# Kernel optimization log

Measured on AMD Instinct MI355X. Metric: run time of the kernel, lower is better.

## Reference

```python
"""Hybrid diffusion / flow-matching backbone: one inference step serving two request groups with shared weights.

Each trunk layer is a single pre-RMSNorm, adaLN-modulated mixer sub-layer with three parallel token mixers fed by
one combined input projection:
  A) 2-D neighbourhood attention over the latent grid (8 x 16 clamped window, learned per-head 2-D relative bias),
  B) chunked spatial-gating MLP (gMLP SGU over 128-position chunks, one 128x128 matrix per channel group),
  C) multi-head latent attention (low-rank compressed KV, decoupled rotary key with 2-D axial rotary on latents).
Each branch output is multiplied by its SiLU gate path, projected to D_MODEL, merged with per-channel sigmoid gates,
then passed through one output projection and added to the residual with the adaLN gate.
Context tokens form an un-noised prefix (modulated by c_ctx, reading only context); latent tokens read context + latents.

Inputs:
  x_prompt        (BATCH, SEQ, D_MODEL)          context tokens of new requests (group i)
  x_sample        (DEC_BATCH, DEC_SEQ, D_MODEL)  noisy latent tokens (group ii), grid rows = DEC_SEQ // GRID_W
  cache_na_k      (DEC_BATCH, DEPTH, PAST_LEN, NA_HEADS, NA_HEAD_DIM)  cached context keys of mixer A
  cache_na_v      (DEC_BATCH, DEPTH, PAST_LEN, NA_HEADS, NA_HEAD_DIM)  cached context values of mixer A
  cache_mla_ckv   (DEC_BATCH, DEPTH, PAST_LEN, MLA_KV_LORA)            cached normalised compressed KV of mixer C
  cache_mla_krope (DEC_BATCH, DEPTH, PAST_LEN, MLA_ROPE)               cached (position-free) decoupled rotary keys
  c               (DEC_BATCH, D_MODEL)  conditioning vectors; c_ctx (D_MODEL,) context modulation vector; weights.
Outputs (tuple):
  y_prompt        (BATCH, SEQ, D_MODEL)
  y_sample        (DEC_BATCH, DEC_SEQ, D_MODEL)
  state_na_k      (BATCH, DEPTH, SEQ, NA_HEADS, NA_HEAD_DIM)
  state_na_v      (BATCH, DEPTH, SEQ, NA_HEADS, NA_HEAD_DIM)
  state_mla_ckv   (BATCH, DEPTH, SEQ, MLA_KV_LORA)
  state_mla_krope (BATCH, DEPTH, SEQ, MLA_ROPE)
"""
import jax, jax.numpy as jnp
from jax import lax
import numpy as np

D_MODEL = 1024
BATCH = 32
SEQ = 256
DEPTH = 2
DEC_BATCH = 8
DEC_SEQ = 1024
PAST_LEN = 256

GRID_W = 64
BRANCH_WIDTH = D_MODEL // 2
N_BRANCH = 3
NA_HEADS = 8
NA_HEAD_DIM = BRANCH_WIDTH // NA_HEADS
NA_WIDTH = NA_HEADS * NA_HEAD_DIM
NA_WIN_H_MAX = 8
NA_WIN_W = 16
NA_QCOL_BLOCK = 16
NA_KCOL_BLOCK = NA_QCOL_BLOCK + NA_WIN_W
SGU_GROUPS = 4
SGU_CHUNK = 128
SGU_WIDTH = BRANCH_WIDTH
SGU_GROUP_DIM = SGU_WIDTH // SGU_GROUPS
MLA_HEADS = 8
MLA_NOPE = 64
MLA_ROPE = 32
MLA_V = BRANCH_WIDTH // MLA_HEADS
MLA_WIDTH = MLA_HEADS * MLA_V
MLA_Q_LORA = 384
MLA_KV_LORA = 256
ROPE_THETA = 10000.0
Q_BLOCK = 128
IN_COLS = 4 * NA_WIDTH + 3 * SGU_WIDTH + MLA_Q_LORA + MLA_KV_LORA + MLA_ROPE + MLA_WIDTH + N_BRANCH * D_MODEL
EPS = 1e-6
NEG_INF = -1e30


def _rmsnorm(x, g):
    xf = x.astype(jnp.float32)
    y = xf * lax.rsqrt(jnp.mean(xf * xf, axis=-1, keepdims=True) + EPS)
    return (y * g.astype(jnp.float32)).astype(x.dtype)


def _layernorm(x):
    xf = x.astype(jnp.float32)
    mu = jnp.mean(xf, axis=-1, keepdims=True)
    var = jnp.mean(jnp.square(xf - mu), axis=-1, keepdims=True)
    return ((xf - mu) * lax.rsqrt(var + EPS)).astype(x.dtype)


def _modulation(cond, w_mod, b_mod):
    m = jnp.einsum('...d,de->...e', jax.nn.silu(cond), w_mod) + b_mod
    return jnp.split(m, 3, axis=-1)


def _split_cols(p):
    sizes = (NA_WIDTH,) * 4 + (SGU_WIDTH,) * 3 + (MLA_Q_LORA, MLA_KV_LORA, MLA_ROPE, MLA_WIDTH, N_BRANCH * D_MODEL)
    return jnp.split(p, np.cumsum(sizes)[:-1].tolist(), axis=-1)


def _pre_mixer(x, shift, scale, norm_g, w_in):
    h = _rmsnorm(x, norm_g) * (1 + scale) + shift
    return _split_cols(jnp.einsum('bnd,de->bne', h, w_in))


def _axial_rope(n_tokens):
    pos = jnp.arange(n_tokens, dtype=jnp.int32)
    row = (pos // GRID_W).astype(jnp.float32)
    col = (pos % GRID_W).astype(jnp.float32)
    n_freq = MLA_ROPE // 4
    inv = ROPE_THETA ** (-jnp.arange(n_freq, dtype=jnp.float32) / n_freq)
    ang = jnp.concatenate([row[:, None] * inv, col[:, None] * inv], axis=-1)
    return jnp.cos(ang), jnp.sin(ang)


def _rope(x, cos, sin):
    x1, x2 = jnp.split(x.astype(jnp.float32), 2, axis=-1)
    return jnp.concatenate([x1 * cos - x2 * sin, x1 * sin + x2 * cos], axis=-1).astype(x.dtype)


def _over_query_blocks(fn, q):
    B, N = q.shape[:2]
    qb = jnp.moveaxis(q.reshape((B, N // Q_BLOCK, Q_BLOCK) + q.shape[2:]), 1, 0)
    o = lax.map(fn, qb)
    return jnp.moveaxis(o, 0, 1).reshape((B, N) + o.shape[3:])


def _context_attention(q, k, v):
    scale = q.shape[-1] ** -0.5

    def block(qi):
        s = jnp.einsum('bqhd,bmhd->bhqm', qi, k).astype(jnp.float32) * scale
        p = jax.nn.softmax(s, axis=-1).astype(v.dtype)
        return jnp.einsum('bhqm,bmhd->bqhd', p, v)

    o = _over_query_blocks(block, q)
    return o.reshape(o.shape[0], o.shape[1], -1)


def _na_latent_attention(q, k, v, k_ctx, v_ctx, rpb):
    B, N, H, dh = q.shape
    rows = N // GRID_W
    wh = min(NA_WIN_H_MAX, rows)
    n_cb = GRID_W // NA_QCOL_BLOCK
    r = np.arange(rows)
    row_idx = np.clip(r - wh // 2, 0, rows - wh)[:, None] + np.arange(wh)[None, :]
    qcol = np.arange(GRID_W).reshape(n_cb, NA_QCOL_BLOCK)
    col_idx = np.clip(qcol[:, 0] - NA_WIN_W // 2, 0, GRID_W - NA_KCOL_BLOCK)[:, None] + np.arange(NA_KCOL_BLOCK)[None, :]
    win_lo = np.clip(qcol - NA_WIN_W // 2, 0, GRID_W - NA_WIN_W)
    in_win = (col_idx[:, None, :] >= win_lo[:, :, None]) & (col_idx[:, None, :] < win_lo[:, :, None] + NA_WIN_W)
    rel_r = row_idx - r[:, None] + NA_WIN_H_MAX - 1
    rel_c = np.clip(col_idx[:, None, :] - qcol[:, :, None] + NA_WIN_W - 1, 0, 2 * NA_WIN_W - 2)
    bias = rpb.astype(jnp.float32)[:, rel_r[:, None, None, :, None], rel_c[None, :, :, None, :]]
    bias = jnp.where(in_win[None, None, :, :, None, :], bias, NEG_INF)
    qb = q.reshape(B, rows, n_cb, NA_QCOL_BLOCK, H, dh)
    gather_r = row_idx[:, :, None, None]
    gather_c = col_idx[None, None, :, :]
    kg = k.reshape(B, rows, GRID_W, H, dh)[:, gather_r, gather_c]
    vg = v.reshape(B, rows, GRID_W, H, dh)[:, gather_r, gather_c]
    scale = dh ** -0.5
    s_loc = jnp.einsum('brjqhd,brwjkhd->bhrjqwk', qb, kg).astype(jnp.float32) * scale + bias
    s_ctx = jnp.einsum('brjqhd,bmhd->bhrjqm', qb, k_ctx).astype(jnp.float32) * scale
    n_loc = wh * NA_KCOL_BLOCK
    s = jnp.concatenate([s_loc.reshape(B, H, rows, n_cb, NA_QCOL_BLOCK, n_loc), s_ctx], axis=-1)
    p = jax.nn.softmax(s, axis=-1).astype(v.dtype)
    p_loc = p[..., :n_loc].reshape(B, H, rows, n_cb, NA_QCOL_BLOCK, wh, NA_KCOL_BLOCK)
    p_ctx = p[..., n_loc:]
    o = jnp.einsum('bhrjqwk,brwjkhd->brjqhd', p_loc, vg) + jnp.einsum('bhrjqm,bmhd->brjqhd', p_ctx, v_ctx)
    return o.reshape(B, N, H * dh)


def _sgu(u, v, w_s, b_s):
    B, N, _ = u.shape
    nc = N // SGU_CHUNK
    u = jax.nn.gelu(u)
    v = _layernorm(jax.nn.gelu(v))
    vg = v.reshape(B, nc, SGU_CHUNK, SGU_GROUPS, SGU_GROUP_DIM)
    mixed = jnp.einsum('gpq,bnqgc->bnpgc', w_s, vg) + b_s.T[:, :, None]
    return u * mixed.reshape(B, N, SGU_WIDTH)


def _mla_q(dq, q_norm, w_uq):
    B, N, _ = dq.shape
    q = jnp.einsum('bnr,re->bne', _rmsnorm(dq, q_norm), w_uq)
    return q.reshape(B, N, MLA_HEADS, MLA_NOPE + MLA_ROPE)


def _mla_expand(c_kv, w_ukv):
    B, L, _ = c_kv.shape
    kv = jnp.einsum('blr,re->ble', c_kv, w_ukv).reshape(B, L, MLA_HEADS, MLA_NOPE + MLA_V)
    return kv[..., :MLA_NOPE], kv[..., MLA_NOPE:]


def _mla_attention(q, k_nope, k_rope, v):
    scale = (MLA_NOPE + MLA_ROPE) ** -0.5

    def block(qi):
        s = (jnp.einsum('bqhd,bmhd->bhqm', qi[..., :MLA_NOPE], k_nope)
             + jnp.einsum('bqhr,bmr->bhqm', qi[..., MLA_NOPE:], k_rope)).astype(jnp.float32) * scale
        p = jax.nn.softmax(s, axis=-1).astype(v.dtype)
        return jnp.einsum('bhqm,bmhd->bqhd', p, v)

    o = _over_query_blocks(block, q)
    return o.reshape(o.shape[0], o.shape[1], MLA_WIDTH)


def _merge(ys, zs, merge_logits, w_branch, w_out):
    B, N, _ = merge_logits.shape
    gated = jnp.stack([y * jax.nn.silu(z) for y, z in zip(ys, zs)], axis=2)
    branch = jnp.einsum('bnkw,kwd->bnkd', gated, w_branch)
    gates = jax.nn.sigmoid(merge_logits).reshape(B, N, N_BRANCH, D_MODEL)
    merged = jnp.sum(gates * branch, axis=2)
    return jnp.einsum('bnd,de->bne', merged, w_out)


def _context_layer(x, c_ctx, lp):
    norm_g, w_mod, b_mod, w_in, na_rpb, sgu_w, sgu_b, q_norm, w_uq, kv_norm, w_ukv, w_branch, w_out = lp
    shift, scale, gate = _modulation(c_ctx, w_mod, b_mod)
    na_q, na_k, na_v, na_z, su, sv, sz, dq, dkv, kr, mz, mg = _pre_mixer(x, shift, scale, norm_g, w_in)
    B, L, _ = x.shape
    hs = (B, L, NA_HEADS, NA_HEAD_DIM)
    k_c, v_c = na_k.reshape(hs), na_v.reshape(hs)
    y_na = _context_attention(na_q.reshape(hs), k_c, v_c)
    y_sgu = _sgu(su, sv, sgu_w, sgu_b)
    q = _mla_q(dq, q_norm, w_uq)
    ckv = _rmsnorm(dkv, kv_norm)
    k_nope, v = _mla_expand(ckv, w_ukv)
    y_mla = _mla_attention(q, k_nope, kr, v)
    out = _merge((y_na, y_sgu, y_mla), (na_z, sz, mz), mg, w_branch, w_out)
    return x + gate * out, k_c, v_c, ckv, kr


def _latent_layer(x, c, k_ctx, v_ctx, ckv_ctx, kr_ctx, cos, sin, lp):
    norm_g, w_mod, b_mod, w_in, na_rpb, sgu_w, sgu_b, q_norm, w_uq, kv_norm, w_ukv, w_branch, w_out = lp
    shift, scale, gate = (m[:, None, :] for m in _modulation(c, w_mod, b_mod))
    na_q, na_k, na_v, na_z, su, sv, sz, dq, dkv, kr, mz, mg = _pre_mixer(x, shift, scale, norm_g, w_in)
    B, N, _ = x.shape
    hs = (B, N, NA_HEADS, NA_HEAD_DIM)
    y_na = _na_latent_attention(na_q.reshape(hs), na_k.reshape(hs), na_v.reshape(hs), k_ctx, v_ctx, na_rpb)
    y_sgu = _sgu(su, sv, sgu_w, sgu_b)
    q = _mla_q(dq, q_norm, w_uq)
    q = jnp.concatenate([q[..., :MLA_NOPE], _rope(q[..., MLA_NOPE:], cos[:, None, :], sin[:, None, :])], axis=-1)
    ckv_all = jnp.concatenate([ckv_ctx, _rmsnorm(dkv, kv_norm)], axis=1)
    kr_all = jnp.concatenate([kr_ctx, _rope(kr, cos, sin)], axis=1)
    k_nope, v = _mla_expand(ckv_all, w_ukv)
    y_mla = _mla_attention(q, k_nope, kr_all, v)
    out = _merge((y_na, y_sgu, y_mla), (na_z, sz, mz), mg, w_branch, w_out)
    return x + gate * out


def setup_inputs(seed: int = 0) -> dict:
    key = jax.random.key(seed)
    ks = jax.random.split(key, 24)
    f32 = jnp.float32

    def nrm(k, shape, s):
        return jax.random.normal(k, shape, f32) * s

    return {
        'x_prompt': nrm(ks[0], (BATCH, SEQ, D_MODEL), 1.0),
        'x_sample': nrm(ks[1], (DEC_BATCH, DEC_SEQ, D_MODEL), 1.0),
        'cache_na_k': nrm(ks[2], (DEC_BATCH, DEPTH, PAST_LEN, NA_HEADS, NA_HEAD_DIM), 1.0),
        'cache_na_v': nrm(ks[3], (DEC_BATCH, DEPTH, PAST_LEN, NA_HEADS, NA_HEAD_DIM), 1.0),
        'cache_mla_ckv': nrm(ks[4], (DEC_BATCH, DEPTH, PAST_LEN, MLA_KV_LORA), 1.0),
        'cache_mla_krope': nrm(ks[5], (DEC_BATCH, DEPTH, PAST_LEN, MLA_ROPE), 1.0),
        'c': nrm(ks[6], (DEC_BATCH, D_MODEL), 1.0),
        'c_ctx': nrm(ks[7], (D_MODEL,), 1.0),
        'norm_g': 1.0 + nrm(ks[8], (DEPTH, D_MODEL), 0.02),
        'w_mod': nrm(ks[9], (DEPTH, D_MODEL, 3 * D_MODEL), D_MODEL ** -0.5),
        'b_mod': nrm(ks[10], (DEPTH, 3 * D_MODEL), 0.02),
        'w_in': nrm(ks[11], (DEPTH, D_MODEL, IN_COLS), D_MODEL ** -0.5),
        'na_rpb': nrm(ks[12], (DEPTH, NA_HEADS, 2 * NA_WIN_H_MAX - 1, 2 * NA_WIN_W - 1), 0.1),
        'sgu_w': nrm(ks[13], (DEPTH, SGU_GROUPS, SGU_CHUNK, SGU_CHUNK), SGU_CHUNK ** -0.5),
        'sgu_b': nrm(ks[14], (DEPTH, SGU_GROUPS, SGU_CHUNK), 0.02),
        'mla_q_norm': 1.0 + nrm(ks[15], (DEPTH, MLA_Q_LORA), 0.02),
        'mla_w_uq': nrm(ks[16], (DEPTH, MLA_Q_LORA, MLA_HEADS * (MLA_NOPE + MLA_ROPE)), MLA_Q_LORA ** -0.5),
        'mla_kv_norm': 1.0 + nrm(ks[17], (DEPTH, MLA_KV_LORA), 0.02),
        'mla_w_ukv': nrm(ks[18], (DEPTH, MLA_KV_LORA, MLA_HEADS * (MLA_NOPE + MLA_V)), MLA_KV_LORA ** -0.5),
        'w_branch': nrm(ks[19], (DEPTH, N_BRANCH, BRANCH_WIDTH, D_MODEL), BRANCH_WIDTH ** -0.5),
        'w_out': nrm(ks[20], (DEPTH, D_MODEL, D_MODEL), D_MODEL ** -0.5),
        'final_norm_g': 1.0 + nrm(ks[21], (D_MODEL,), 0.02),
    }


def reference(x_prompt, x_sample, cache_na_k, cache_na_v, cache_mla_ckv, cache_mla_krope, c, c_ctx,
              norm_g, w_mod, b_mod, w_in, na_rpb, sgu_w, sgu_b, mla_q_norm, mla_w_uq, mla_kv_norm,
              mla_w_ukv, w_branch, w_out, final_norm_g):
    xp = x_prompt
    xs = x_sample
    cos, sin = _axial_rope(x_sample.shape[1])
    ks_, vs_, ckvs_, krs_ = [], [], [], []
    for l in range(DEPTH):
        lp = (norm_g[l], w_mod[l], b_mod[l], w_in[l], na_rpb[l], sgu_w[l], sgu_b[l], mla_q_norm[l],
              mla_w_uq[l], mla_kv_norm[l], mla_w_ukv[l], w_branch[l], w_out[l])
        xp, k_c, v_c, ckv_c, kr_c = _context_layer(xp, c_ctx, lp)
        ks_.append(k_c)
        vs_.append(v_c)
        ckvs_.append(ckv_c)
        krs_.append(kr_c)
        xs = _latent_layer(xs, c, cache_na_k[:, l], cache_na_v[:, l], cache_mla_ckv[:, l],
                           cache_mla_krope[:, l], cos, sin, lp)
    y_prompt = _rmsnorm(xp, final_norm_g)
    y_sample = _rmsnorm(xs, final_norm_g)
    state_na_k = jnp.stack(ks_, axis=1)
    state_na_v = jnp.stack(vs_, axis=1)
    state_mla_ckv = jnp.stack(ckvs_, axis=1)
    state_mla_krope = jnp.stack(krs_, axis=1)
    return (y_prompt, y_sample, state_na_k, state_na_v, state_mla_ckv, state_mla_krope)
```

## Files before the change

kernel.hip:

```cpp
#include <hip/hip_runtime.h>
#include <hip/hip_cooperative_groups.h>
#include <cstdio>
namespace cg = cooperative_groups;

#ifndef PROBE_DUP
#define PROBE_DUP -1
#endif
#ifndef PROBE_DUP2
#define PROBE_DUP2 -1
#endif
#ifndef PROBE_SYNC
#define PROBE_SYNC 0
#endif
#ifndef ATT_REP
#define ATT_REP 1
#endif
#ifndef USE_COOP
#define USE_COOP 1
#endif

typedef unsigned short u16;
typedef __attribute__((ext_vector_type(8))) __bf16 bf16x8;
typedef __attribute__((ext_vector_type(16))) float f32x16;
#define DEV __device__ __forceinline__
__device__ __forceinline__ int tid_opaque() { int t = threadIdx.x; asm volatile("" : "+v"(t)); return t; }
#define TIDX tid_

constexpr size_t A256(size_t x) { return (x + 255) & ~(size_t)255; }
constexpr size_t O_WIN = 0;
constexpr size_t O_WUQ = O_WIN + A256(2ull * 7936 * 1024 * 2);
constexpr size_t O_WUKV = O_WUQ + A256(2ull * 768 * 384 * 2);
constexpr size_t O_WBR = O_WUKV + A256(2ull * 1024 * 256 * 2);
constexpr size_t O_WOUT = O_WBR + A256(2ull * 3 * 1024 * 512 * 2);
constexpr size_t O_SGUW = O_WOUT + A256(2ull * 1024 * 1024 * 2);
constexpr size_t O_KC = O_SGUW + A256(2ull * 4 * 128 * 128 * 2);
constexpr size_t O_VTC = O_KC + A256(2ull * 8 * 256 * 512 * 2);
constexpr size_t O_MOD = O_VTC + A256(2ull * 8 * 256 * 512 * 2);
constexpr size_t O_H = O_MOD + A256(2ull * 9 * 3072 * 4);
constexpr size_t O_QNA = O_H + A256(8192ull * 1024 * 2);
constexpr size_t O_KNA = O_QNA + A256(8192ull * 512 * 2);
constexpr size_t O_VTNA = O_KNA + A256(8192ull * 512 * 2);
constexpr size_t O_ZA = O_VTNA + A256(8192ull * 512 * 2);
constexpr size_t O_ZB = O_ZA + A256(8192ull * 512 * 2);
constexpr size_t O_ZC = O_ZB + A256(8192ull * 512 * 2);
constexpr size_t O_GU = O_ZC + A256(8192ull * 512 * 2);
constexpr size_t O_GVT = O_GU + A256(8192ull * 512 * 2);
constexpr size_t O_DQ = O_GVT + A256(8192ull * 512 * 2);
constexpr size_t O_DKV = O_DQ + A256(8192ull * 384 * 2);
constexpr size_t O_KRF = O_DKV + A256(8192ull * 256 * 2);
constexpr size_t O_GATES = O_KRF + A256(8192ull * 32 * 4);
constexpr size_t O_CKV = O_GATES + A256(8192ull * 3072 * 2);
constexpr size_t O_KR = O_CKV + A256(10240ull * 256 * 2);
constexpr size_t O_KNOPE = O_KR + A256(10240ull * 32 * 2);
constexpr size_t O_VTM = O_KNOPE + A256(10240ull * 512 * 2);
constexpr size_t O_END = O_VTM + A256(10240ull * 512 * 2);
constexpr size_t O_BAR = O_END;
constexpr size_t BAR_BYTES = 16384;
static_assert(O_BAR + BAR_BYTES <= 256ull * 1024 * 1024, "workspace too large");

constexpr size_t OUT_Y = 0;
constexpr size_t OUT_SK = 16777216;
constexpr size_t OUT_SV = 25165824;
constexpr size_t OUT_CKV = 33554432;
constexpr size_t OUT_SKR = 37748736;

struct Params {
  const float *x_prompt, *x_sample, *cache_na_k, *cache_na_v, *cache_ckv, *cache_kr, *c, *c_ctx;
  const float *norm_g, *w_mod, *b_mod, *w_in, *na_rpb, *sgu_w, *sgu_b, *q_norm, *w_uq, *kv_norm, *w_ukv, *w_branch, *w_out, *final_g;
  float* out;
  char* ws;
};

DEV u16 f2bf(float f) { unsigned u = __float_as_uint(f); u += 0x7fffu + ((u >> 16) & 1u); return (u16)(u >> 16); }
DEV float bf2f(u16 h) { return __uint_as_float(((unsigned)h) << 16); }
typedef __attribute__((ext_vector_type(2))) __bf16 bf16x2;
DEV unsigned pack2(float a, float b) { bf16x2 v; v[0] = (__bf16)a; v[1] = (__bf16)b; return __builtin_bit_cast(unsigned, v); }
DEV void st4bf(u16* p, float a, float b, float c, float d) { uint2 v; v.x = pack2(a, b); v.y = pack2(c, d); *(uint2*)p = v; }
DEV void ld4bf(const u16* p, float& a, float& b, float& c, float& d) {
  uint2 v = *(const uint2*)p;
  a = __uint_as_float(v.x << 16); b = __uint_as_float(v.x & 0xffff0000u);
  c = __uint_as_float(v.y << 16); d = __uint_as_float(v.y & 0xffff0000u);
}
DEV float wave_sum(float v) {
#pragma unroll
  for (int o = 32; o > 0; o >>= 1) v += __shfl_xor(v, o);
  return v;
}
DEV float sigmoid_f(float x) { return 1.f / (1.f + __expf(-x)); }
DEV float silu_f(float x) { return x / (1.f + __expf(-x)); }
DEV float gelu_f(float x) { float u = 0.7978845608028654f * (x + 0.044715f * x * x * x); return x / (1.f + __expf(-2.f * u)); }

DEV void gemm_mainloop(const u16* P, int ldp, const u16* Q, int ldq, int K, char* smem, f32x16 (&acc)[2][2], const int tid_) {
  const int t = TIDX, lane = t & 63, w = t >> 6, wm = w >> 1, wn = w & 1;
  const int lr = t >> 3, ch = t & 7;
  const u16* pg = P + (size_t)lr * ldp + ch * 8;
  const u16* qg = Q + (size_t)lr * ldq + ch * 8;
  const size_t sp = (size_t)32 * ldp, sq = (size_t)32 * ldq;
  const int soff = lr * 128 + ((ch ^ ((t >> 4) & 7)) << 4);
  const int sw = (lane >> 1) & 7;
  const int prow = (wm * 64 + (lane & 31)) * 128;
  const int qrow = (wn * 64 + (lane & 31)) * 128;
  uint4 p0, p1, p2, p3, q0, q1, q2, q3;
#define GLOAD(k0) do { p0 = *(const uint4*)(pg + (k0)); p1 = *(const uint4*)(pg + sp + (k0)); p2 = *(const uint4*)(pg + 2 * sp + (k0)); p3 = *(const uint4*)(pg + 3 * sp + (k0)); \
                       q0 = *(const uint4*)(qg + (k0)); q1 = *(const uint4*)(qg + sq + (k0)); q2 = *(const uint4*)(qg + 2 * sq + (k0)); q3 = *(const uint4*)(qg + 3 * sq + (k0)); } while (0)
#define SWRITE(base) do { char* b_ = (base) + soff; *(uint4*)(b_) = p0; *(uint4*)(b_ + 4096) = p1; *(uint4*)(b_ + 8192) = p2; *(uint4*)(b_ + 12288) = p3; \
                          *(uint4*)(b_ + 16384) = q0; *(uint4*)(b_ + 20480) = q1; *(uint4*)(b_ + 24576) = q2; *(uint4*)(b_ + 28672) = q3; } while (0)
  GLOAD(0);
  SWRITE(smem);
  __syncthreads();
  const int nk = K >> 6;
  for (int kt = 0; kt < nk; kt++) {
    const int k0 = min(kt + 1, nk - 1) << 6;
    GLOAD(k0);
    asm volatile("" ::: "memory"); __builtin_amdgcn_sched_barrier(0);
    const char* bP = smem + (kt & 1) * 32768;
    const char* bQ = bP + 16384;
#pragma unroll
    for (int s = 0; s < 4; s++) {
      const int co = ((s * 2 + (lane >> 5)) ^ sw) << 4;
      const bf16x8 pf0 = *(const bf16x8*)(bP + prow + co), pf1 = *(const bf16x8*)(bP + prow + 4096 + co);
      const bf16x8 qf0 = *(const bf16x8*)(bQ + qrow + co), qf1 = *(const bf16x8*)(bQ + qrow + 4096 + co);
      acc[0][0] = __builtin_amdgcn_mfma_f32_32x32x16_bf16(qf0, pf0, acc[0][0], 0, 0, 0);
      acc[0][1] = __builtin_amdgcn_mfma_f32_32x32x16_bf16(qf1, pf0, acc[0][1], 0, 0, 0);
      acc[1][0] = __builtin_amdgcn_mfma_f32_32x32x16_bf16(qf0, pf1, acc[1][0], 0, 0, 0);
      acc[1][1] = __builtin_amdgcn_mfma_f32_32x32x16_bf16(qf1, pf1, acc[1][1], 0, 0, 0);
    }
    asm volatile("" ::: "memory"); __builtin_amdgcn_sched_barrier(0);
    SWRITE(smem + ((kt + 1) & 1) * 32768);
    __syncthreads();
  }
#undef GLOAD
#undef SWRITE
}

DEV void gemm_mainloop64(const u16* P, int ldp, const u16* Q, int ldq, int K, char* smem, f32x16 (&acc)[2], const int tid_) {
  const int t = TIDX, lane = t & 63, w = t >> 6, wm = w >> 1, wn = w & 1;
  const int lr = t >> 3, ch = t & 7;
  const u16* pg = P + (size_t)lr * ldp + ch * 8;
  const u16* qg = Q + (size_t)lr * ldq + ch * 8;
  const size_t sp = (size_t)32 * ldp, sq = (size_t)32 * ldq;
  const int soff = lr * 128 + ((ch ^ ((t >> 4) & 7)) << 4);
  const int sw = (lane >> 1) & 7;
  const int prow = (wm * 32 + (lane & 31)) * 128;
  const int qrow = (wn * 64 + (lane & 31)) * 128;
  uint4 p0, p1, q0, q1, q2, q3;
#define GLOAD(k0) do { p0 = *(const uint4*)(pg + (k0)); p1 = *(const uint4*)(pg + sp + (k0)); \
                       q0 = *(const uint4*)(qg + (k0)); q1 = *(const uint4*)(qg + sq + (k0)); q2 = *(const uint4*)(qg + 2 * sq + (k0)); q3 = *(const uint4*)(qg + 3 * sq + (k0)); } while (0)
#define SWRITE(base) do { char* b_ = (base) + soff; *(uint4*)(b_) = p0; *(uint4*)(b_ + 4096) = p1; \
                          *(uint4*)(b_ + 16384) = q0; *(uint4*)(b_ + 20480) = q1; *(uint4*)(b_ + 24576) = q2; *(uint4*)(b_ + 28672) = q3; } while (0)
  GLOAD(0);
  SWRITE(smem);
  __syncthreads();
  const int nk = K >> 6;
  for (int kt = 0; kt < nk; kt++) {
    const int k0 = min(kt + 1, nk - 1) << 6;
    GLOAD(k0);
    asm volatile("" ::: "memory"); __builtin_amdgcn_sched_barrier(0);
    const char* bP = smem + (kt & 1) * 32768;
    const char* bQ = bP + 16384;
#pragma unroll
    for (int s = 0; s < 4; s++) {
      const int co = ((s * 2 + (lane >> 5)) ^ sw) << 4;
      const bf16x8 pf0 = *(const bf16x8*)(bP + prow + co);
      const bf16x8 qf0 = *(const bf16x8*)(bQ + qrow + co), qf1 = *(const bf16x8*)(bQ + qrow + 4096 + co);
      acc[0] = __builtin_amdgcn_mfma_f32_32x32x16_bf16(qf0, pf0, acc[0], 0, 0, 0);
      acc[1] = __builtin_amdgcn_mfma_f32_32x32x16_bf16(qf1, pf0, acc[1], 0, 0, 0);
    }
    asm volatile("" ::: "memory"); __builtin_amdgcn_sched_barrier(0);
    SWRITE(smem + ((kt + 1) & 1) * 32768);
    __syncthreads();
  }
#undef GLOAD
#undef SWRITE
}

DEV void acc_zero(f32x16 (&acc)[2][2]) {
#pragma unroll
  for (int a = 0; a < 2; a++)
#pragma unroll
    for (int b = 0; b < 2; b++)
#pragma unroll
      for (int r = 0; r < 16; r++) acc[a][b][r] = 0.f;
}

template <class F>
DEV void epi_foreach(const f32x16 (&acc)[2][2], const int tid_, F f) {
  const int lane = TIDX & 63, w = TIDX >> 6, wm = w >> 1, wn = w & 1;
#pragma unroll
  for (int a = 0; a < 2; a++)
#pragma unroll
    for (int b = 0; b < 2; b++)
#pragma unroll
      for (int rg = 0; rg < 4; rg++) {
        const int i = wm * 64 + a * 32 + (lane & 31);
        const int j = wn * 64 + b * 32 + rg * 8 + (lane >> 5) * 4;
        f(i, j, acc[a][b][rg * 4 + 0], acc[a][b][rg * 4 + 1], acc[a][b][rg * 4 + 2], acc[a][b][rg * 4 + 3]);
      }
}

DEV void tile_map(int li, int MPX, int xcd, int& m, int& n) {
  const int g = MPX * 8;
  const int ng = li / g, wv = li % g;
  m = xcd * MPX + (wv % MPX);
  n = ng * 8 + (wv / MPX);
}

DEV void tconv_tile(const float* __restrict__ src, int ldsrc, int k0, int n0, u16* __restrict__ dst, int lddst, int drow0, float* tile, const int tid_) {
  const int t = TIDX;
  {
    const int n = t & 31, kk = t >> 5;
#pragma unroll
    for (int p = 0; p < 8; p++) {
      const int k = kk + p * 8;
      tile[k * 33 + n] = src[(size_t)(k0 + k) * ldsrc + n0 + n];
    }
  }
  __syncthreads();
  {
    const int k = t & 63, nn = t >> 6;
#pragma unroll
    for (int p = 0; p < 8; p++) {
      const int n2 = nn + p * 4;
      dst[(size_t)(drow0 + n2) * lddst + k0 + k] = f2bf(tile[k * 33 + n2]);
    }
  }
  __syncthreads();
}

DEV void phase_prep(const Params& p, char* smem, const int tid_) {
  const int t = TIDX;
  constexpr int N_MOD = 192;
  constexpr int T_IN = 3920, T_UQ = 144, T_UKV = 128, T_BR = 768, T_OUT = 512, T_CV = 512;
  constexpr int T_L = T_IN + T_UQ + T_UKV + T_BR + T_OUT + T_CV;
  constexpr int N_TC = 2 * T_L;
  constexpr int N_SG = 64, N_KC = 1024;
  constexpr int TOTAL = N_MOD + N_TC + N_SG + N_KC;
  float* MOD = (float*)(p.ws + O_MOD);
  for (int item = blockIdx.x; item < TOTAL; item += gridDim.x) {
    if (item < N_MOD) {
      const int l = item / 96, e0 = (item % 96) * 32;
      float* sc = (float*)smem;
      for (int idx = t; idx < 9216; idx += 256) {
        const int c9 = idx >> 10, d = idx & 1023;
        const float v = (c9 == 0) ? p.c_ctx[d] : p.c[(c9 - 1) * 1024 + d];
        sc[idx] = silu_f(v);
      }
      __syncthreads();
      const int col = t & 31, slab = t >> 5;
      float a[9];
#pragma unroll
      for (int c9 = 0; c9 < 9; c9++) a[c9] = 0.f;
      const float* wp = p.w_mod + ((size_t)l * 1024 + slab * 128) * 3072 + e0 + col;
#pragma unroll 4
      for (int dd = 0; dd < 128; dd++) {
        const float wv = wp[(size_t)dd * 3072];
        const int d = slab * 128 + dd;
#pragma unroll
        for (int c9 = 0; c9 < 9; c9++) a[c9] += sc[c9 * 1024 + d] * wv;
      }
      float* red = sc + 9216;
#pragma unroll
      for (int c9 = 0; c9 < 9; c9++) red[(slab * 9 + c9) * 32 + col] = a[c9];
      __syncthreads();
      for (int idx = t; idx < 288; idx += 256) {
        const int c9 = idx >> 5, cc = idx & 31;
        float sum = 0.f;
#pragma unroll
        for (int sl = 0; sl < 8; sl++) sum += red[(sl * 9 + c9) * 32 + cc];
        MOD[(l * 9 + c9) * 3072 + e0 + cc] = sum + p.b_mod[l * 3072 + e0 + cc];
      }
      __syncthreads();
    } else if (item < N_MOD + N_TC) {
      const int ti = item - N_MOD;
      const int l = ti / T_L;
      int r = ti % T_L;
      const float* src; u16* dst; int ldsrc, lddst, k0, n0, drow;
      if (r < T_IN) {
        const int nt = r >> 4, kt = r & 15;
        src = p.w_in + (size_t)l * 1024 * 7840; ldsrc = 7840; k0 = kt * 64; n0 = nt * 32;
        dst = (u16*)(p.ws + O_WIN) + (size_t)l * 7936 * 1024; lddst = 1024;
        drow = (n0 < 4224) ? n0 : (n0 == 4224 ? 7808 : n0 - 32);
      } else if ((r -= T_IN) < T_UQ) {
        const int nt = r / 6, kt = r % 6;
        src = p.w_uq + (size_t)l * 384 * 768; ldsrc = 768; k0 = kt * 64; n0 = nt * 32;
        dst = (u16*)(p.ws + O_WUQ) + (size_t)l * 768 * 384; lddst = 384; drow = n0;
      } else if ((r -= T_UQ) < T_UKV) {
        const int nt = r >> 2, kt = r & 3;
        src = p.w_ukv + (size_t)l * 256 * 1024; ldsrc = 1024; k0 = kt * 64; n0 = nt * 32;
        dst = (u16*)(p.ws + O_WUKV) + (size_t)l * 1024 * 256; lddst = 256;
        const int hh = n0 >> 7, jj = n0 & 127;
        drow = (jj < 64) ? (hh * 64 + jj) : (512 + hh * 64 + jj - 64);
      } else if ((r -= T_UKV) < T_BR) {
        const int kb = r >> 8, r2 = r & 255;
        const int nt = r2 >> 3, kt = r2 & 7;
        src = p.w_branch + (size_t)(l * 3 + kb) * 512 * 1024; ldsrc = 1024; k0 = kt * 64; n0 = nt * 32;
        dst = (u16*)(p.ws + O_WBR) + (size_t)(l * 3 + kb) * 1024 * 512; lddst = 512; drow = n0;
      } else if ((r -= T_BR) < T_OUT) {
        const int nt = r >> 4, kt = r & 15;
        src = p.w_out + (size_t)l * 1024 * 1024; ldsrc = 1024; k0 = kt * 64; n0 = nt * 32;
        dst = (u16*)(p.ws + O_WOUT) + (size_t)l * 1024 * 1024; lddst = 1024; drow = n0;
      } else {
        r -= T_OUT;
        const int b = r >> 6, r2 = r & 63;
        const int nt = r2 >> 2, kt = r2 & 3;
        src = p.cache_na_v + (size_t)(b * 2 + l) * 256 * 512; ldsrc = 512; k0 = kt * 64; n0 = nt * 32;
        dst = (u16*)(p.ws + O_VTC) + (size_t)(l * 8 + b) * 512 * 256; lddst = 256; drow = n0;
      }
      tconv_tile(src, ldsrc, k0, n0, dst, lddst, drow, (float*)smem, tid_);
    } else if (item < N_MOD + N_TC + N_SG) {
      const int it = item - N_MOD - N_TC;
      const size_t e = (size_t)it * 2048 + t * 8;
      const float4 a = *(const float4*)(p.sgu_w + e), b = *(const float4*)(p.sgu_w + e + 4);
      u16* d = (u16*)(p.ws + O_SGUW) + e;
      st4bf(d, a.x, a.y, a.z, a.w); st4bf(d + 4, b.x, b.y, b.z, b.w);
    } else {
      const int it = item - N_MOD - N_TC - N_SG;
      const size_t e = (size_t)it * 2048 + t * 8;
      const int l = (int)(e >> 20), b = (int)(e >> 17) & 7; const size_t rest = e & 131071;
      const float* s = p.cache_na_k + ((size_t)(b * 2 + l) << 17) + rest;
      const float4 a = *(const float4*)s, bb = *(const float4*)(s + 4);
      u16* d = (u16*)(p.ws + O_KC) + e;
      st4bf(d, a.x, a.y, a.z, a.w); st4bf(d + 4, bb.x, bb.y, bb.z, bb.w);
    }
  }
}

DEV const float* xrow_in(const Params& p, int l, int s, int tl) {
  if (l == 0) return (s == 0 ? p.x_prompt : p.x_sample) + (size_t)tl * 1024;
  return p.out + OUT_Y + (size_t)s * 8388608 + (size_t)tl * 1024;
}
DEV int cond_idx(int s, int tl) { return s == 0 ? 0 : 1 + (tl >> 10); }

DEV void phase_h(const Params& p, int l, int s, const int tid_) {
  const int lane = TIDX & 63, wave = TIDX >> 6;
  u16* H = (u16*)(p.ws + O_H);
  const float* MOD = (const float*)(p.ws + O_MOD);
  for (int item = blockIdx.x; item < 2048; item += gridDim.x) {
    const int tl = item * 4 + wave;
    const float* x = xrow_in(p, l, s, tl);
    const float* mod = MOD + (size_t)(l * 9 + cond_idx(s, tl)) * 3072;
    float4 v[4];
    float ss = 0.f;
#pragma unroll
    for (int i = 0; i < 4; i++) {
      v[i] = *(const float4*)(x + i * 256 + lane * 4);
      ss += v[i].x * v[i].x + v[i].y * v[i].y + v[i].z * v[i].z + v[i].w * v[i].w;
    }
    ss = wave_sum(ss);
    const float rstd = rsqrtf(ss * (1.f / 1024.f) + 1e-6f);
#pragma unroll
    for (int i = 0; i < 4; i++) {
      const int col = i * 256 + lane * 4;
      const float4 g = *(const float4*)(p.norm_g + l * 1024 + col);
      const float4 sh = *(const float4*)(mod + col);
      const float4 sc = *(const float4*)(mod + 1024 + col);
      st4bf(H + (size_t)tl * 1024 + col, v[i].x * rstd * g.x * (1.f + sc.x) + sh.x, v[i].y * rstd * g.y * (1.f + sc.y) + sh.y,
            v[i].z * rstd * g.z * (1.f + sc.z) + sh.z, v[i].w * rstd * g.w * (1.f + sc.w) + sh.w);
    }
  }
}

DEV void phase_in(const Params& p, int l, int s, char* smem, const int tid_) {
  const int xcd = blockIdx.x & 7, lb = blockIdx.x >> 3, nb = gridDim.x >> 3;
  const u16* H = (const u16*)(p.ws + O_H);
  const u16* W = (const u16*)(p.ws + O_WIN) + (size_t)l * 7936 * 1024;
  u16* QNA = (u16*)(p.ws + O_QNA); u16* KNA = (u16*)(p.ws + O_KNA); u16* VTNA = (u16*)(p.ws + O_VTNA);
  u16* ZA = (u16*)(p.ws + O_ZA); u16* ZB = (u16*)(p.ws + O_ZB); u16* ZC = (u16*)(p.ws + O_ZC);
  u16* GU = (u16*)(p.ws + O_GU); u16* GVT = (u16*)(p.ws + O_GVT);
  u16* DQ = (u16*)(p.ws + O_DQ); u16* DKV = (u16*)(p.ws + O_DKV); float* KRF = (float*)(p.ws + O_KRF);
  u16* GATES = (u16*)(p.ws + O_GATES);
  float* out = p.out;
  for (int li = lb; li < 8 * 62; li += nb) {
    int m, n;
    tile_map(li, 8, xcd, m, n);
    const int m0 = m * 128, n0 = n * 128;
    const bool swapped = (n >= 8 && n < 12) || (n >= 20 && n < 24);
    const u16* Hm = H + (size_t)m0 * 1024;
    const u16* Wn = W + (size_t)n0 * 1024;
    f32x16 acc[2][2];
    acc_zero(acc);
    gemm_mainloop(swapped ? Wn : Hm, 1024, swapped ? Hm : Wn, 1024, 1024, smem, acc, tid_);
    if (n < 4) {
      epi_foreach(acc, tid_, [&](int i, int j, float v0, float v1, float v2, float v3) {
        st4bf(QNA + (size_t)(m0 + i) * 512 + n0 + j, v0, v1, v2, v3);
      });
    } else if (n < 8) {
      epi_foreach(acc, tid_, [&](int i, int j, float v0, float v1, float v2, float v3) {
        const int T = m0 + i, col = n0 - 512 + j;
        st4bf(KNA + (size_t)T * 512 + col, v0, v1, v2, v3);
        if (s == 0) {
          const int b = T >> 8, sq = T & 255;
          *(float4*)(out + OUT_SK + ((size_t)(b * 2 + l) * 256 + sq) * 512 + col) = make_float4(v0, v1, v2, v3);
        }
      });
    } else if (n < 12) {
      epi_foreach(acc, tid_, [&](int i, int j, float v0, float v1, float v2, float v3) {
        const int dva = n0 - 1024 + i, tok = m0 + j;
        if (s == 0) {
          const int b = tok >> 8, sq = tok & 255;
          st4bf(VTNA + ((size_t)(b * 512 + dva)) * 256 + sq, v0, v1, v2, v3);
          float* o = out + OUT_SV + ((size_t)(b * 2 + l) * 256 + sq) * 512 + dva;
          o[0] = v0; o[512] = v1; o[1024] = v2; o[1536] = v3;
        } else {
          const int b = tok >> 10, nn = tok & 1023;
          st4bf(VTNA + ((size_t)(b * 512 + dva)) * 1024 + nn, v0, v1, v2, v3);
        }
      });
    } else if (n < 16) {
      epi_foreach(acc, tid_, [&](int i, int j, float v0, float v1, float v2, float v3) {
        st4bf(ZA + (size_t)(m0 + i) * 512 + n0 - 1536 + j, silu_f(v0), silu_f(v1), silu_f(v2), silu_f(v3));
      });
    } else if (n < 20) {
      epi_foreach(acc, tid_, [&](int i, int j, float v0, float v1, float v2, float v3) {
        st4bf(GU + (size_t)(m0 + i) * 512 + n0 - 2048 + j, gelu_f(v0), gelu_f(v1), gelu_f(v2), gelu_f(v3));
      });
    } else if (n < 24) {
      epi_foreach(acc, tid_, [&](int i, int j, float v0, float v1, float v2, float v3) {
        const int c = n0 - 2560 + i, tok = m0 + j;
        const int chunk = tok >> 7, q = tok & 127;
        st4bf(GVT + ((size_t)chunk * 512 + c) * 128 + q, gelu_f(v0), gelu_f(v1), gelu_f(v2), gelu_f(v3));
      });
    } else if (n < 28) {
      epi_foreach(acc, tid_, [&](int i, int j, float v0, float v1, float v2, float v3) {
        st4bf(ZB + (size_t)(m0 + i) * 512 + n0 - 3072 + j, silu_f(v0), silu_f(v1), silu_f(v2), silu_f(v3));
      });
    } else if (n < 31) {
      epi_foreach(acc, tid_, [&](int i, int j, float v0, float v1, float v2, float v3) {
        st4bf(DQ + (size_t)(m0 + i) * 384 + n0 - 3584 + j, v0, v1, v2, v3);
      });
    } else if (n < 33) {
      epi_foreach(acc, tid_, [&](int i, int j, float v0, float v1, float v2, float v3) {
        st4bf(DKV + (size_t)(m0 + i) * 256 + n0 - 3968 + j, v0, v1, v2, v3);
      });
    } else if (n < 37) {
      epi_foreach(acc, tid_, [&](int i, int j, float v0, float v1, float v2, float v3) {
        st4bf(ZC + (size_t)(m0 + i) * 512 + n0 - 4224 + j, silu_f(v0), silu_f(v1), silu_f(v2), silu_f(v3));
      });
    } else if (n < 61) {
      epi_foreach(acc, tid_, [&](int i, int j, float v0, float v1, float v2, float v3) {
        st4bf(GATES + (size_t)(m0 + i) * 3072 + n0 - 4736 + j, sigmoid_f(v0), sigmoid_f(v1), sigmoid_f(v2), sigmoid_f(v3));
      });
    } else {
      epi_foreach(acc, tid_, [&](int i, int j, float v0, float v1, float v2, float v3) {
        if (j < 32) {
          const int T = m0 + i;
          *(float4*)(KRF + (size_t)T * 32 + j) = make_float4(v0, v1, v2, v3);
          if (s == 0) {
            const int b = T >> 8, sq = T & 255;
            *(float4*)(out + OUT_SKR + ((size_t)(b * 2 + l) * 256 + sq) * 32 + j) = make_float4(v0, v1, v2, v3);
          }
        }
      });
    }
  }
}

DEV void phase_rows(const Params& p, int l, int s, char* smem, const int tid_) {
  const int t = TIDX, lane = t & 63, wave = t >> 6;
  u16* DQ = (u16*)(p.ws + O_DQ); const u16* DKV = (const u16*)(p.ws + O_DKV); const float* KRF = (const float*)(p.ws + O_KRF);
  u16* CKV = (u16*)(p.ws + O_CKV); u16* KR = (u16*)(p.ws + O_KR); u16* GVT = (u16*)(p.ws + O_GVT);
  const int n_row = 2048, n_ln = 64, n_cache = (s == 1) ? 512 : 0;
  const int total = n_row + n_ln + n_cache;
  for (int item = blockIdx.x; item < total; item += gridDim.x) {
    if (item < n_row) {
      const int tl = item * 4 + wave;
      {
        u16* r = DQ + (size_t)tl * 384;
        float v[6]; float ss = 0.f;
#pragma unroll
        for (int i = 0; i < 6; i++) { v[i] = bf2f(r[i * 64 + lane]); ss += v[i] * v[i]; }
        ss = wave_sum(ss);
        const float rstd = rsqrtf(ss * (1.f / 384.f) + 1e-6f);
#pragma unroll
        for (int i = 0; i < 6; i++) r[i * 64 + lane] = f2bf(v[i] * rstd * p.q_norm[l * 384 + i * 64 + lane]);
      }
      {
        float a, b, c, d;
        ld4bf(DKV + (size_t)tl * 256 + lane * 4, a, b, c, d);
        float ss = wave_sum(a * a + b * b + c * c + d * d);
        const float rstd = rsqrtf(ss * (1.f / 256.f) + 1e-6f);
        const float4 g = *(const float4*)(p.kv_norm + l * 256 + lane * 4);
        a *= rstd * g.x; b *= rstd * g.y; c *= rstd * g.z; d *= rstd * g.w;
        const int row = (s == 0) ? tl : ((tl >> 10) * 1280 + 256 + (tl & 1023));
        st4bf(CKV + (size_t)row * 256 + lane * 4, a, b, c, d);
        if (s == 0) {
          const int bb = tl >> 8, sq = tl & 255;
          *(float4*)(p.out + OUT_CKV + ((size_t)(bb * 2 + l) * 256 + sq) * 256 + lane * 4) = make_float4(a, b, c, d);
        }
      }
      if (lane < 16) {
        const float x1 = KRF[(size_t)tl * 32 + lane], x2 = KRF[(size_t)tl * 32 + 16 + lane];
        if (s == 0) {
          KR[(size_t)tl * 32 + lane] = f2bf(x1);
          KR[(size_t)tl * 32 + 16 + lane] = f2bf(x2);
        } else {
          const int nn = tl & 1023;
          const float pos = (lane < 8) ? (float)(nn >> 6) : (float)(nn & 63);
          const float inv = powf(10000.f, -(float)(lane & 7) * 0.125f);
          const float ang = pos * inv;
          const float cs = cosf(ang), sn = sinf(ang);
          const int row = (tl >> 10) * 1280 + 256 + nn;
          KR[(size_t)row * 32 + lane] = f2bf(x1 * cs - x2 * sn);
          KR[(size_t)row * 32 + 16 + lane] = f2bf(x1 * sn + x2 * cs);
        }
      }
    } else if (item < n_row + n_ln) {
      const int chunk = item - n_row;
      u16* g = GVT + (size_t)chunk * 512 * 128;
      const int q = t & 127, half = t >> 7;
      float sum = 0.f, sq = 0.f;
      for (int c = half * 256; c < half * 256 + 256; c++) { const float v = bf2f(g[c * 128 + q]); sum += v; sq += v * v; }
      float* red = (float*)smem;
      red[(half * 2 + 0) * 128 + q] = sum; red[(half * 2 + 1) * 128 + q] = sq;
      __syncthreads();
      sum = red[q] + red[256 + q]; sq = red[128 + q] + red[384 + q];
      const float mu = sum * (1.f / 512.f);
      const float var = fmaxf(sq * (1.f / 512.f) - mu * mu, 0.f);
      const float rstd = rsqrtf(var + 1e-6f);
      for (int c = half * 256; c < half * 256 + 256; c++) { const float v = bf2f(g[c * 128 + q]); g[c * 128 + q] = f2bf((v - mu) * rstd); }
      __syncthreads();
    } else {
      const int rowi = (item - n_row - n_ln) * 4 + wave;
      const int b = rowi >> 8, m = rowi & 255;
      const float4 a = *(const float4*)(p.cache_ckv + ((size_t)(b * 2 + l) * 256 + m) * 256 + lane * 4);
      st4bf(CKV + (size_t)(b * 1280 + m) * 256 + lane * 4, a.x, a.y, a.z, a.w);
      if (lane < 32) KR[(size_t)(b * 1280 + m) * 32 + lane] = f2bf(p.cache_kr[((size_t)(b * 2 + l) * 256 + m) * 32 + lane]);
    }
  }
}

typedef __attribute__((ext_vector_type(4))) float f32x4;
struct AttnSrc { const u16* k; const u16* kr; const u16* vt; int vts; };
struct AttnState { f32x4 o[4]; float mx, ls; };
constexpr int ATT_VST = 136;

struct AttnRegs { uint4 k0, k1, k2, v0, v1; };
template <int DQK>
DEV void attn_gload(const AttnSrc& src, AttnRegs& r, int t) {
  const int row = t >> 3, c8 = (t & 7) * 8;
  r.k0 = *(const uint4*)(src.k + (size_t)row * 512 + c8);
  r.k1 = *(const uint4*)(src.k + (size_t)(row + 32) * 512 + c8);
  r.v0 = *(const uint4*)(src.vt + (size_t)row * src.vts + c8);
  r.v1 = *(const uint4*)(src.vt + (size_t)(row + 32) * src.vts + c8);
  if (DQK == 96) r.k2 = *(const uint4*)(src.kr + (size_t)(t >> 2) * 32 + (t & 3) * 8);
}
template <int DQK>
DEV void attn_swrite(char* buf, const AttnRegs& r, int t) {
  constexpr int KST = DQK * 2 + 16;
  const int row = t >> 3, c16 = (t & 7) * 16;
  char* vb = buf + 64 * KST;
  *(uint4*)(buf + row * KST + c16) = make_uint4(r.k0.x, r.k0.y, r.k0.z, r.k0.w);
  *(uint4*)(buf + (row + 32) * KST + c16) = make_uint4(r.k1.x, r.k1.y, r.k1.z, r.k1.w);
  char* vp = vb + row * ATT_VST + c16;
  *(uint2*)vp = make_uint2(r.v0.x, r.v0.y);
  *(uint2*)(vp + 8) = make_uint2(r.v0.z, r.v0.w);
  vp += 32 * ATT_VST;
  *(uint2*)vp = make_uint2(r.v1.x, r.v1.y);
  *(uint2*)(vp + 8) = make_uint2(r.v1.z, r.v1.w);
  if (DQK == 96) *(uint4*)(buf + (t >> 2) * KST + 128 + (t & 3) * 16) = make_uint4(r.k2.x, r.k2.y, r.k2.z, r.k2.w);
}

template <int DQK, int NT, bool LOCAL>
DEV void attn_compute(const char* buf, const bf16x8 qf0, const bf16x8 qf1, const bf16x8 qf2, AttnState& st, float scale, int koff0, const float* biasrow, int qc, int wlo, const int tid_) {
  constexpr int KST = DQK * 2 + 16;
  const int lane = TIDX & 63, r16 = lane & 15, g = lane >> 4;
  const char* vb = buf + 64 * KST;
  f32x4 s[NT];
#pragma unroll
  for (int t = 0; t < NT; t++) {
    s[t] = f32x4{0.f, 0.f, 0.f, 0.f};
    const char* kp = buf + (koff0 + t * 16 + r16) * KST + g * 16;
    s[t] = __builtin_amdgcn_mfma_f32_16x16x32_bf16(*(const bf16x8*)(kp), qf0, s[t], 0, 0, 0);
    s[t] = __builtin_amdgcn_mfma_f32_16x16x32_bf16(*(const bf16x8*)(kp + 64), qf1, s[t], 0, 0, 0);
    if (DQK == 96) s[t] = __builtin_amdgcn_mfma_f32_16x16x32_bf16(*(const bf16x8*)(kp + 128), qf2, s[t], 0, 0, 0);
  }
  float mloc = st.mx;
#pragma unroll
  for (int t = 0; t < NT; t++)
#pragma unroll
    for (int e = 0; e < 4; e++) {
      float v = s[t][e] * scale;
      if (LOCAL) {
        const int kc = koff0 + t * 16 + 4 * g + e;
        const int bi = min(max(kc - qc + 15, 0), 30);
        const float bv = biasrow[bi];
        v = (kc >= wlo && kc < wlo + 16) ? v + bv : -1e30f;
      }
      s[t][e] = v;
      mloc = fmaxf(mloc, v);
    }
  mloc = fmaxf(mloc, __shfl_xor(mloc, 16));
  mloc = fmaxf(mloc, __shfl_xor(mloc, 32));
  const float alpha = __expf(st.mx - mloc);
  st.mx = mloc;
  float psum = 0.f;
#pragma unroll
  for (int t = 0; t < NT; t++)
#pragma unroll
    for (int e = 0; e < 4; e++) {
      const float pv = __expf(s[t][e] - mloc);
      s[t][e] = pv;
      psum += pv;
    }
  st.ls = st.ls * alpha + psum;
#pragma unroll
  for (int dt = 0; dt < 4; dt++) st.o[dt] *= alpha;
#pragma unroll
  for (int kb = 0; kb < NT / 2; kb++) {
    bf16x8 pf;
#pragma unroll
    for (int e = 0; e < 4; e++) { pf[e] = (__bf16)s[2 * kb][e]; pf[4 + e] = (__bf16)s[2 * kb + 1][e]; }
#pragma unroll
    for (int dt = 0; dt < 4; dt++) {
      const char* vp = vb + (dt * 16 + r16) * ATT_VST + (koff0 + 4 * g) * 2 + kb * 64;
      const uint2 a0 = *(const uint2*)vp, a1 = *(const uint2*)(vp + 32);
      const uint4 av = make_uint4(a0.x, a0.y, a1.x, a1.y);
      st.o[dt] = __builtin_amdgcn_mfma_f32_16x16x32_bf16(__builtin_bit_cast(bf16x8, av), pf, st.o[dt], 0, 0, 0);
    }
  }
}

template <int MODE>
DEV void attn_item(const Params& p, int l, int it, char* smem, const int tid_) {
  constexpr int DQK = (MODE >= 2) ? 96 : 64;
  constexpr int KST = DQK * 2 + 16;
  constexpr int BUFSZ = 64 * KST + 64 * ATT_VST;
  const int t = TIDX, lane = t & 63, w = t >> 6, r16 = lane & 15, g = lane >> 4;
  int b, h, tl0, nst, r = 0;
  if (MODE == 0 || MODE == 2) { b = it >> 5; h = (it >> 2) & 7; tl0 = b * 256 + (it & 3) * 64; nst = 4; }
  else { b = it >> 7; h = (it >> 4) & 7; r = it & 15; tl0 = b * 1024 + r * 64; nst = (MODE == 1) ? 12 : 20; }
  const int tl = tl0 + w * 16 + r16;
  const int wr0 = min(max(r - 4, 0), 8);
  const u16* KNA = (const u16*)(p.ws + O_KNA); const u16* VTNA = (const u16*)(p.ws + O_VTNA);
  const u16* KC = (const u16*)(p.ws + O_KC); const u16* VTC = (const u16*)(p.ws + O_VTC);
  const u16* KNOPE = (const u16*)(p.ws + O_KNOPE); const u16* KR = (const u16*)(p.ws + O_KR); const u16* VTM = (const u16*)(p.ws + O_VTM);
  auto get_src = [&](int st) {
    AttnSrc s;
    s.kr = nullptr;
    if (MODE == 0) {
      s.k = KNA + (size_t)(b * 256 + st * 64) * 512 + h * 64; s.vt = VTNA + (size_t)(b * 512 + h * 64) * 256 + st * 64; s.vts = 256;
    } else if (MODE == 1) {
      if (st < 8) {
        const int krow = wr0 + st;
        s.k = KNA + (size_t)(b * 1024 + krow * 64) * 512 + h * 64; s.vt = VTNA + (size_t)(b * 512 + h * 64) * 1024 + krow * 64; s.vts = 1024;
      } else {
        const int m0 = (st - 8) * 64;
        s.k = KC + ((size_t)(l * 8 + b) * 256 + m0) * 512 + h * 64; s.vt = VTC + ((size_t)(l * 8 + b) * 512 + h * 64) * 256 + m0; s.vts = 256;
      }
    } else if (MODE == 2) {
      s.k = KNOPE + (size_t)(b * 256 + st * 64) * 512 + h * 64; s.kr = KR + (size_t)(b * 256 + st * 64) * 32;
      s.vt = VTM + (size_t)(b * 512 + h * 64) * 256 + st * 64; s.vts = 256;
    } else {
      s.k = KNOPE + (size_t)(b * 1280 + st * 64) * 512 + h * 64; s.kr = KR + (size_t)(b * 1280 + st * 64) * 32;
      s.vt = VTM + (size_t)(b * 512 + h * 64) * 1280 + st * 64; s.vts = 1280;
    }
    return s;
  };
  bf16x8 qf0, qf1, qf2;
  if (MODE < 2) {
    const u16* qp = (const u16*)(p.ws + O_QNA) + (size_t)tl * 512 + h * 64 + 8 * g;
    qf0 = *(const bf16x8*)qp; qf1 = *(const bf16x8*)(qp + 32); qf2 = qf0;
  } else {
    const u16* qp = (const u16*)(p.ws + O_H) + (size_t)tl * 768 + h * 96;
    qf0 = *(const bf16x8*)(qp + 8 * g); qf1 = *(const bf16x8*)(qp + 32 + 8 * g);
    if (MODE == 2) {
      qf2 = *(const bf16x8*)(qp + 64 + 8 * g);
    } else {
      const uint4 own = *(const uint4*)(qp + 64 + 8 * g), oth = *(const uint4*)(qp + 64 + 8 * (g ^ 2));
      const unsigned ow[4] = {own.x, own.y, own.z, own.w}, ot[4] = {oth.x, oth.y, oth.z, oth.w};
      const int nn = tl & 1023;
      const float pos = (g & 1) ? (float)(nn & 63) : (float)(nn >> 6);
      bf16x8 qr;
#pragma unroll
      for (int e = 0; e < 8; e++) {
        const float a = __uint_as_float((e & 1) ? (ow[e >> 1] & 0xffff0000u) : (ow[e >> 1] << 16));
        const float c = __uint_as_float((e & 1) ? (ot[e >> 1] & 0xffff0000u) : (ot[e >> 1] << 16));
        const float inv = powf(10000.f, -(float)e * 0.125f);
        const float ang = pos * inv;
        const float cs = cosf(ang), sn = sinf(ang);
        const float v = (g < 2) ? (a * cs - c * sn) : (c * sn + a * cs);
        qr[e] = (__bf16)v;
      }
      qf2 = qr;
    }
  }
  float* biasl = (float*)(smem + 2 * BUFSZ);
  if (MODE == 1) {
    for (int i = t; i < 465; i += 256) biasl[i] = p.na_rpb[(size_t)(l * 8 + h) * 465 + i];
  }
  AttnState st;
#pragma unroll 1
  for (int rep = 0; rep < ATT_REP; rep++) {
  if (ATT_REP > 1) asm volatile("" :: "v"(st.o[0][0]), "v"(st.ls));
#pragma unroll
  for (int dt = 0; dt < 4; dt++) st.o[dt] = f32x4{0.f, 0.f, 0.f, 0.f};
  st.mx = -1e30f; st.ls = 0.f;
  const float scale = (MODE >= 2) ? 0.10206207261596575f : 0.125f;
  const int qc = w * 16 + r16;
  const int wlo = min(max(qc - 8, 0), 48);
  const int wstart = min(max(16 * w - 8, 0), 32);
  AttnRegs rg;
  rg.k2 = make_uint4(0, 0, 0, 0);
  {
    const AttnSrc s0 = get_src(0);
    attn_gload<DQK>(s0, rg, t);
    attn_swrite<DQK>(smem, rg, t);
  }
  __syncthreads();
  for (int sidx = 0; sidx < nst; sidx++) {
    { const AttnSrc sn = get_src(min(sidx + 1, nst - 1)); attn_gload<DQK>(sn, rg, t); }
    asm volatile("" ::: "memory"); __builtin_amdgcn_sched_barrier(0);
    const char* buf = smem + (sidx & 1) * BUFSZ;
    if (MODE == 1 && sidx < 8) attn_compute<DQK, 2, true>(buf, qf0, qf1, qf2, st, scale, wstart, biasl + (wr0 + sidx - r + 7) * 31, qc, wlo, tid_);
    else attn_compute<DQK, 4, false>(buf, qf0, qf1, qf2, st, scale, 0, nullptr, 0, 0, tid_);
    asm volatile("" ::: "memory"); __builtin_amdgcn_sched_barrier(0);
    attn_swrite<DQK>(smem + ((sidx + 1) & 1) * BUFSZ, rg, t);
    __syncthreads();
  }
  }
  float lt = st.ls;
  lt += __shfl_xor(lt, 16);
  lt += __shfl_xor(lt, 32);
  const float inv = 1.f / lt;
  u16* Z = (u16*)(p.ws + (MODE < 2 ? O_ZA : O_ZC)) + (size_t)tl * 512 + h * 64 + 4 * g;
#pragma unroll
  for (int dt = 0; dt < 4; dt++) {
    float a, bb, c, d;
    ld4bf(Z + dt * 16, a, bb, c, d);
    st4bf(Z + dt * 16, st.o[dt][0] * inv * a, st.o[dt][1] * inv * bb, st.o[dt][2] * inv * c, st.o[dt][3] * inv * d);
  }
}

DEV void phase_mix(const Params& p, int l, int s, char* smem, const int tid_) {
  const int n_att = 1024;
  const int n_sgu = 256, n_q = 384, n_kv = (s == 0) ? 512 : 640;
  const int total = n_att + n_sgu + n_q + n_kv;
  for (int item = blockIdx.x; item < total; item += gridDim.x) {
    if (item < n_att) {
      if (s == 0) attn_item<0>(p, l, item, smem, tid_); else attn_item<1>(p, l, item, smem, tid_);
    } else if (item < n_att + n_sgu) {
      const int it = item - n_att, chunk = it >> 2, g = it & 3;
      const u16* Wg = (const u16*)(p.ws + O_SGUW) + (size_t)(l * 4 + g) * 128 * 128;
      const u16* V = (const u16*)(p.ws + O_GVT) + ((size_t)chunk * 512 + g * 128) * 128;
      const u16* GU = (const u16*)(p.ws + O_GU); u16* ZB = (u16*)(p.ws + O_ZB);
      f32x16 acc[2][2];
      acc_zero(acc);
      gemm_mainloop(Wg, 128, V, 128, 128, smem, acc, tid_);
      epi_foreach(acc, tid_, [&](int i, int j, float v0, float v1, float v2, float v3) {
        const float bs = p.sgu_b[(l * 4 + g) * 128 + i];
        const size_t off = (size_t)(chunk * 128 + i) * 512 + g * 128 + j;
        float u0, u1, u2, u3, z0, z1, z2, z3;
        ld4bf(GU + off, u0, u1, u2, u3);
        ld4bf(ZB + off, z0, z1, z2, z3);
        st4bf(ZB + off, u0 * (v0 + bs) * z0, u1 * (v1 + bs) * z1, u2 * (v2 + bs) * z2, u3 * (v3 + bs) * z3);
      });
    } else if (item < n_att + n_sgu + n_q) {
      const int it = item - n_att - n_sgu, m = it / 6, n = it % 6;
      const u16* DQ = (const u16*)(p.ws + O_DQ) + (size_t)m * 128 * 384;
      const u16* W = (const u16*)(p.ws + O_WUQ) + (size_t)l * 768 * 384 + (size_t)n * 128 * 384;
      u16* QM = (u16*)(p.ws + O_H);
      f32x16 acc[2][2];
      acc_zero(acc);
      gemm_mainloop(DQ, 384, W, 384, 384, smem, acc, tid_);
      epi_foreach(acc, tid_, [&](int i, int j, float v0, float v1, float v2, float v3) {
        st4bf(QM + (size_t)(m * 128 + i) * 768 + n * 128 + j, v0, v1, v2, v3);
      });
    } else {
      const int it = item - n_att - n_sgu - n_q, m = it >> 3, n = it & 7;
      const u16* C = (const u16*)(p.ws + O_CKV) + (size_t)m * 128 * 256;
      const u16* W = (const u16*)(p.ws + O_WUKV) + (size_t)l * 1024 * 256 + (size_t)n * 128 * 256;
      const bool swapped = n >= 4;
      f32x16 acc[2][2];
      acc_zero(acc);
      gemm_mainloop(swapped ? W : C, 256, swapped ? C : W, 256, 256, smem, acc, tid_);
      if (!swapped) {
        u16* KNOPE = (u16*)(p.ws + O_KNOPE);
        epi_foreach(acc, tid_, [&](int i, int j, float v0, float v1, float v2, float v3) {
          st4bf(KNOPE + (size_t)(m * 128 + i) * 512 + n * 128 + j, v0, v1, v2, v3);
        });
      } else {
        u16* VTM = (u16*)(p.ws + O_VTM);
        const int S = (s == 0) ? 256 : 1280;
        epi_foreach(acc, tid_, [&](int i, int j, float v0, float v1, float v2, float v3) {
          const int ch = (n - 4) * 128 + i, row = m * 128 + j;
          const int b = row / S, mm = row % S;
          st4bf(VTM + ((size_t)b * 512 + ch) * S + mm, v0, v1, v2, v3);
        });
      }
    }
  }
}

DEV void phase_mla(const Params& p, int l, int s, char* smem, const int tid_) {
  for (int item = blockIdx.x; item < 1024; item += gridDim.x) {
    if (s == 0) attn_item<2>(p, l, item, smem, tid_); else attn_item<3>(p, l, item, smem, tid_);
  }
}

DEV void phase_merge(const Params& p, int l, int s, char* smem, const int tid_) {
  const int xcd = blockIdx.x & 7, lb = blockIdx.x >> 3, nb = gridDim.x >> 3;
  const u16* GATES = (const u16*)(p.ws + O_GATES);
  u16* MG = (u16*)(p.ws + O_H);
  const int lane = TIDX & 63, w = TIDX >> 6, wm = w >> 1, wn = w & 1;
  for (int li = lb; li < 128; li += nb) {
    int m, n;
    tile_map(li, 16, xcd, m, n);
    f32x16 macc[2];
#pragma unroll
    for (int b = 0; b < 2; b++)
#pragma unroll
      for (int r = 0; r < 16; r++) macc[b][r] = 0.f;
    const int i = wm * 32 + (lane & 31);
#pragma unroll 1
    for (int k = 0; k < 3; k++) {
      const u16* A = (const u16*)(p.ws + (k == 0 ? O_ZA : (k == 1 ? O_ZB : O_ZC))) + (size_t)m * 64 * 512;
      const u16* W = (const u16*)(p.ws + O_WBR) + (size_t)(l * 3 + k) * 1024 * 512 + (size_t)n * 128 * 512;
      f32x16 acc[2];
#pragma unroll
      for (int b = 0; b < 2; b++)
#pragma unroll
        for (int r = 0; r < 16; r++) acc[b][r] = 0.f;
      gemm_mainloop64(A, 512, W, 512, 512, smem, acc, tid_);
#pragma unroll
      for (int b = 0; b < 2; b++)
#pragma unroll
        for (int rg = 0; rg < 4; rg++) {
          const int j = wn * 64 + b * 32 + rg * 8 + (lane >> 5) * 4;
          float g0, g1, g2, g3;
          ld4bf(GATES + (size_t)(m * 64 + i) * 3072 + k * 1024 + n * 128 + j, g0, g1, g2, g3);
          macc[b][rg * 4 + 0] += g0 * acc[b][rg * 4 + 0];
          macc[b][rg * 4 + 1] += g1 * acc[b][rg * 4 + 1];
          macc[b][rg * 4 + 2] += g2 * acc[b][rg * 4 + 2];
          macc[b][rg * 4 + 3] += g3 * acc[b][rg * 4 + 3];
        }
    }
#pragma unroll
    for (int b = 0; b < 2; b++)
#pragma unroll
      for (int rg = 0; rg < 4; rg++) {
        const int j = wn * 64 + b * 32 + rg * 8 + (lane >> 5) * 4;
        st4bf(MG + (size_t)(m * 64 + i) * 1024 + n * 128 + j, macc[b][rg * 4 + 0], macc[b][rg * 4 + 1], macc[b][rg * 4 + 2], macc[b][rg * 4 + 3]);
      }
  }
}

DEV void phase_out(const Params& p, int l, int s, char* smem, const int tid_) {
  const int xcd = blockIdx.x & 7, lb = blockIdx.x >> 3, nb = gridDim.x >> 3;
  const u16* MG = (const u16*)(p.ws + O_H);
  const float* MOD = (const float*)(p.ws + O_MOD);
  for (int li = lb; li < 64; li += nb) {
    int m, n;
    tile_map(li, 8, xcd, m, n);
    f32x16 acc[2][2];
    acc_zero(acc);
    gemm_mainloop(MG + (size_t)m * 128 * 1024, 1024, (const u16*)(p.ws + O_WOUT) + (size_t)l * 1024 * 1024 + (size_t)n * 128 * 1024, 1024, 1024, smem, acc, tid_);
    epi_foreach(acc, tid_, [&](int i, int j, float v0, float v1, float v2, float v3) {
      const int tl = m * 128 + i, col = n * 128 + j;
      const float4 x = *(const float4*)(xrow_in(p, l, s, tl) + col);
      const float4 g = *(const float4*)(MOD + (size_t)(l * 9 + cond_idx(s, tl)) * 3072 + 2048 + col);
      *(float4*)(p.out + OUT_Y + (size_t)s * 8388608 + (size_t)tl * 1024 + col) =
          make_float4(x.x + g.x * v0, x.y + g.y * v1, x.z + g.z * v2, x.w + g.w * v3);
    });
  }
}

DEV void phase_final(const Params& p, const int tid_) {
  const int lane = TIDX & 63, wave = TIDX >> 6;
  for (int item = blockIdx.x; item < 4096; item += gridDim.x) {
    float* x = p.out + OUT_Y + (size_t)(item * 4 + wave) * 1024;
    float4 v[4];
    float ss = 0.f;
#pragma unroll
    for (int i = 0; i < 4; i++) {
      v[i] = *(const float4*)(x + i * 256 + lane * 4);
      ss += v[i].x * v[i].x + v[i].y * v[i].y + v[i].z * v[i].z + v[i].w * v[i].w;
    }
    ss = wave_sum(ss);
    const float rstd = rsqrtf(ss * (1.f / 1024.f) + 1e-6f);
#pragma unroll
    for (int i = 0; i < 4; i++) {
      const int col = i * 256 + lane * 4;
      const float4 g = *(const float4*)(p.final_g + col);
      *(float4*)(x + col) = make_float4(v[i].x * rstd * g.x, v[i].y * rstd * g.y, v[i].z * rstd * g.z, v[i].w * rstd * g.w);
    }
  }
}

#define XB_TMO      128
#define XB_XCNT(j)  (256  + 64 * (j))
#define XB_XSUB(j)  (1280 + 64 * (j))
#define XB_XGEN(j)  (2304 + 64 * (j))
#define XB_TOP      3328
#define XB_TOPGEN   3392
#define XCD_BAR_WORDS 3456
#define XB_SPIN_CAP (1u << 18)
#define LAS __attribute__((address_space(3)))

__device__ __forceinline__ unsigned xb_ld(unsigned* p)              { return __hip_atomic_load(p, __ATOMIC_RELAXED, __HIP_MEMORY_SCOPE_AGENT); }
__device__ __forceinline__ unsigned xb_add(unsigned* p, unsigned v) { return __hip_atomic_fetch_add(p, v, __ATOMIC_RELAXED, __HIP_MEMORY_SCOPE_AGENT); }
__device__ __forceinline__ unsigned xb_xcc_id() { return (unsigned)__builtin_amdgcn_s_getreg((3 << 11) | 20) & 0xFu; }
#define XB_SPIN(cond, bar) do { unsigned _sp = 0; while (cond) { __builtin_amdgcn_s_sleep(1); \
    if ((++_sp & 255u) == 0u) { if (xb_ld(&(bar)[XB_TMO])) break; if (_sp > XB_SPIN_CAP) { atomicAdd(&(bar)[XB_TMO], 1u); break; } } } } while (0)

struct XcdBarrier {
    unsigned* bar; unsigned x;
    volatile LAS unsigned* st;
};

__device__ __forceinline__ XcdBarrier xcd_barrier_post(unsigned* bar, volatile LAS unsigned* st) {
    XcdBarrier b; b.bar = bar; b.x = xb_xcc_id(); b.st = st;
    if ((int)threadIdx.x == 0) (void)xb_add(&bar[XB_XCNT(b.x)], 1u);
    return b;
}
__device__ __forceinline__ void xcd_barrier_complete(unsigned* bar, unsigned x, unsigned& nloc, unsigned& nx) {
    const unsigned G = gridDim.x * gridDim.y * gridDim.z;
    unsigned sum, cnt, mine, sp = 0u;
    for (;;) {
        sum = 0u; cnt = 0u; mine = 0u;
#pragma unroll
        for (unsigned j = 0; j < 16; ++j) { const unsigned c = xb_ld(&bar[XB_XCNT(j)]); sum += c; cnt += (c > 0u) ? 1u : 0u; mine = (j == x) ? c : mine; }
        if (sum == G) break;
        __builtin_amdgcn_s_sleep(1);
        if ((++sp & 255u) == 0u) { if (xb_ld(&bar[XB_TMO])) break; if (sp > XB_SPIN_CAP) { atomicAdd(&bar[XB_TMO], 1u); break; } }
    }
    nloc = mine > 0u ? mine : 1u; nx = cnt > 0u ? cnt : 1u;
}

__device__ __forceinline__ void xcd_barrier(const XcdBarrier& b) {
    asm volatile("s_waitcnt vmcnt(0)" ::: "memory");
    __syncthreads();
    if ((int)threadIdx.x == 0) {
        unsigned* bar = b.bar;
        __builtin_amdgcn_s_waitcnt(0);
        unsigned nloc = b.st[0], nx = b.st[1];
        if (nloc == 0u) { xcd_barrier_complete(bar, b.x, nloc, nx); b.st[0] = nloc; b.st[1] = nx; }
        const unsigned old = xb_add(&bar[XB_XSUB(b.x)], 1u);
        const unsigned gen = old / nloc;
        if (old + 1u == (gen + 1u) * nloc) {
            __builtin_amdgcn_fence(__ATOMIC_RELEASE, "agent");
            asm volatile("s_waitcnt vmcnt(0)" ::: "memory");
            const unsigned og = xb_add(&bar[XB_TOP], 1u);
            const unsigned tg = og / nx;
            if (og + 1u == (tg + 1u) * nx) xb_add(&bar[XB_TOPGEN], 1u);
            else XB_SPIN(xb_ld(&bar[XB_TOPGEN]) == tg, bar);
            __builtin_amdgcn_fence(__ATOMIC_ACQUIRE, "agent");
            xb_add(&bar[XB_XGEN(b.x)], 1u);
            asm volatile("s_waitcnt vmcnt(0)" ::: "memory");
        } else {
            XB_SPIN(xb_ld(&bar[XB_XGEN(b.x)]) == gen, bar);
            __builtin_amdgcn_fence(__ATOMIC_ACQUIRE, "agent");
            asm volatile("s_waitcnt vmcnt(0)" ::: "memory");
        }
    }
    __syncthreads();
}


DEV void run_phase(const Params& p, int ph, int l, int s, char* smem) {
  const int tid_ = tid_opaque();
  switch (ph) {
    case 0: phase_prep(p, smem, tid_); break;
    case 1: phase_h(p, l, s, tid_); break;
    case 2: phase_in(p, l, s, smem, tid_); break;
    case 3: phase_rows(p, l, s, smem, tid_); break;
    case 4: phase_mix(p, l, s, smem, tid_); break;
    case 5: phase_mla(p, l, s, smem, tid_); break;
    case 6: phase_merge(p, l, s, smem, tid_); break;
    case 7: phase_out(p, l, s, smem, tid_); break;
    default: phase_final(p, tid_); break;
  }
}

__global__ void __launch_bounds__(256, 2) phase_kernel(Params p, int ph, int l, int s) {
  __shared__ __attribute__((aligned(16))) char smem[65536];
  run_phase(p, ph, l, s, smem);
}

__global__ void __launch_bounds__(256, 2) mega_kernel(Params p) {
  __shared__ __attribute__((aligned(16))) char smem[65536];
  __shared__ uint4 xb_words;
  if (threadIdx.x == 0) xb_words = make_uint4(0u, 0u, 0u, 0u);
  __syncthreads();
  XcdBarrier xb = xcd_barrier_post((unsigned*)(p.ws + O_BAR), (volatile LAS unsigned*)&xb_words);
  if (p.ws == nullptr) cg::this_grid().sync();
#pragma unroll 1
  for (int step = 0; step < 30; step++) {
    int ph, l = 0, s = 0;
    if (step == 0) ph = 0;
    else if (step == 29) ph = 8;
    else { const int q = (step - 1) / 7; ph = 1 + (step - 1) % 7; l = q >> 1; s = q & 1; }
    run_phase(p, ph, l, s, smem);
    if (ph == PROBE_DUP || ph == PROBE_DUP2) { xcd_barrier(xb); run_phase(p, ph, l, s, smem); }
    if (PROBE_SYNC) xcd_barrier(xb);
    if (step < 29) xcd_barrier(xb);
  }
}

extern "C" void kernel_launch(void* const* d_in, const int* in_sizes, int n_in, void* d_out, int out_size, void* d_ws, size_t ws_size,
                              hipStream_t stream) {
  Params p{};
  const float** pp = (const float**)&p;
  for (int i = 0; i < 22; i++) pp[i] = (const float*)d_in[i];
  p.out = (float*)d_out;
  p.ws = (char*)d_ws;
#if USE_COOP
  static int grid_blocks = 0;
  if (!grid_blocks) {
    int dev = 0, cus = 0, per_cu = 0;
    hipGetDevice(&dev);
    hipDeviceGetAttribute(&cus, hipDeviceAttributeMultiprocessorCount, dev);
    hipOccupancyMaxActiveBlocksPerMultiprocessor(&per_cu, mega_kernel, 256, 0);
    if (per_cu > 2) per_cu = 2;
    grid_blocks = cus * per_cu;
    grid_blocks &= ~7;
  }
  hipMemsetAsync((char*)d_ws + O_BAR, 0, BAR_BYTES, stream);
  void* args[] = {&p};
  hipError_t e = hipLaunchCooperativeKernel((void*)mega_kernel, dim3(grid_blocks), dim3(256), args, 0, stream);
  if (e != hipSuccess) fprintf(stderr, "cooperative launch failed: %s (grid %d)\n", hipGetErrorString(e), grid_blocks);
#else
  const int G = 512;
  phase_kernel<<<G, 256, 0, stream>>>(p, 0, 0, 0);
  for (int l = 0; l < 2; l++)
    for (int s = 0; s < 2; s++)
      for (int ph = 1; ph <= 7; ph++) phase_kernel<<<G, 256, 0, stream>>>(p, ph, l, s);
  phase_kernel<<<G, 256, 0, stream>>>(p, 8, 0, 0);
#endif
}
```

Measured before the change: 2.613 ms.

## Unroll GEMM mainloop with dual register sets, remap blocks by XCD, widen prep tiles

The GEMM mainloops are unrolled by two with two register staging sets, so global loads for the tile after next are in flight while the current tile computes. Blocks are renumbered at runtime from the XCD they actually landed on, which makes the per-XCD work split in the in/merge/out phases reflect real placement. Weight conversion tiles double in K with packed bf16x2 stores. The GVT LayerNorm is split into four slabs per chunk, with values held in registers to avoid rereading. DQ normalisation writes to a new buffer instead of in place. The extra registers may lower occupancy, and the block remapping depends on the barrier counters being consistent.

Measured after the change: 2.311 ms. 1.13x faster.

```diff
diff --git a/kernel.hip b/kernel.hip
--- a/kernel.hip
+++ b/kernel.hip
@@ -54,7 +54,8 @@
 constexpr size_t O_KNOPE = O_KR + A256(10240ull * 32 * 2);
 constexpr size_t O_VTM = O_KNOPE + A256(10240ull * 512 * 2);
 constexpr size_t O_END = O_VTM + A256(10240ull * 512 * 2);
-constexpr size_t O_BAR = O_END;
+constexpr size_t O_DQN = O_END;
+constexpr size_t O_BAR = O_DQN + A256(8192ull * 384 * 2);
 constexpr size_t BAR_BYTES = 16384;
 static_assert(O_BAR + BAR_BYTES <= 256ull * 1024 * 1024, "workspace too large");
 
@@ -100,37 +101,49 @@
   const int sw = (lane >> 1) & 7;
   const int prow = (wm * 64 + (lane & 31)) * 128;
   const int qrow = (wn * 64 + (lane & 31)) * 128;
-  uint4 p0, p1, p2, p3, q0, q1, q2, q3;
-#define GLOAD(k0) do { p0 = *(const uint4*)(pg + (k0)); p1 = *(const uint4*)(pg + sp + (k0)); p2 = *(const uint4*)(pg + 2 * sp + (k0)); p3 = *(const uint4*)(pg + 3 * sp + (k0)); \
-                       q0 = *(const uint4*)(qg + (k0)); q1 = *(const uint4*)(qg + sq + (k0)); q2 = *(const uint4*)(qg + 2 * sq + (k0)); q3 = *(const uint4*)(qg + 3 * sq + (k0)); } while (0)
-#define SWRITE(base) do { char* b_ = (base) + soff; *(uint4*)(b_) = p0; *(uint4*)(b_ + 4096) = p1; *(uint4*)(b_ + 8192) = p2; *(uint4*)(b_ + 12288) = p3; \
-                          *(uint4*)(b_ + 16384) = q0; *(uint4*)(b_ + 20480) = q1; *(uint4*)(b_ + 24576) = q2; *(uint4*)(b_ + 28672) = q3; } while (0)
-  GLOAD(0);
-  SWRITE(smem);
+  uint4 a0, a1, a2, a3, a4, a5, a6, a7, b0, b1, b2, b3, b4, b5, b6, b7;
+#define GLOAD_A(k0) do { a0 = *(const uint4*)(pg + (k0)); a1 = *(const uint4*)(pg + sp + (k0)); a2 = *(const uint4*)(pg + 2 * sp + (k0)); a3 = *(const uint4*)(pg + 3 * sp + (k0)); \
+                         a4 = *(const uint4*)(qg + (k0)); a5 = *(const uint4*)(qg + sq + (k0)); a6 = *(const uint4*)(qg + 2 * sq + (k0)); a7 = *(const uint4*)(qg + 3 * sq + (k0)); } while (0)
+#define GLOAD_B(k0) do { b0 = *(const uint4*)(pg + (k0)); b1 = *(const uint4*)(pg + sp + (k0)); b2 = *(const uint4*)(pg + 2 * sp + (k0)); b3 = *(const uint4*)(pg + 3 * sp + (k0)); \
+                         b4 = *(const uint4*)(qg + (k0)); b5 = *(const uint4*)(qg + sq + (k0)); b6 = *(const uint4*)(qg + 2 * sq + (k0)); b7 = *(const uint4*)(qg + 3 * sq + (k0)); } while (0)
+#define SWRITE_A(base) do { char* b_ = (base) + soff; *(uint4*)(b_) = a0; *(uint4*)(b_ + 4096) = a1; *(uint4*)(b_ + 8192) = a2; *(uint4*)(b_ + 12288) = a3; \
+                            *(uint4*)(b_ + 16384) = a4; *(uint4*)(b_ + 20480) = a5; *(uint4*)(b_ + 24576) = a6; *(uint4*)(b_ + 28672) = a7; } while (0)
+#define SWRITE_B(base) do { char* b_ = (base) + soff; *(uint4*)(b_) = b0; *(uint4*)(b_ + 4096) = b1; *(uint4*)(b_ + 8192) = b2; *(uint4*)(b_ + 12288) = b3; \
+                            *(uint4*)(b_ + 16384) = b4; *(uint4*)(b_ + 20480) = b5; *(uint4*)(b_ + 24576) = b6; *(uint4*)(b_ + 28672) = b7; } while (0)
+#define COMPUTE(base) do { const char* bP = (base); const char* bQ = bP + 16384; \
+    _Pragma("unroll") for (int s = 0; s < 4; s++) { \
+      const int co = ((s * 2 + (lane >> 5)) ^ sw) << 4; \
+      const bf16x8 pf0 = *(const bf16x8*)(bP + prow + co), pf1 = *(const bf16x8*)(bP + prow + 4096 + co); \
+      const bf16x8 qf0 = *(const bf16x8*)(bQ + qrow + co), qf1 = *(const bf16x8*)(bQ + qrow + 4096 + co); \
+      acc[0][0] = __builtin_amdgcn_mfma_f32_32x32x16_bf16(qf0, pf0, acc[0][0], 0, 0, 0); \
+      acc[0][1] = __builtin_amdgcn_mfma_f32_32x32x16_bf16(qf1, pf0, acc[0][1], 0, 0, 0); \
+      acc[1][0] = __builtin_amdgcn_mfma_f32_32x32x16_bf16(qf0, pf1, acc[1][0], 0, 0, 0); \
+      acc[1][1] = __builtin_amdgcn_mfma_f32_32x32x16_bf16(qf1, pf1, acc[1][1], 0, 0, 0); } } while (0)
+#define PIN() do { asm volatile("" ::: "memory"); __builtin_amdgcn_sched_barrier(0); } while (0)
+  const int nk = K >> 6;
+  GLOAD_A(0);
+  SWRITE_A(smem);
+  GLOAD_A(64);
   __syncthreads();
-  const int nk = K >> 6;
-  for (int kt = 0; kt < nk; kt++) {
-    const int k0 = min(kt + 1, nk - 1) << 6;
-    GLOAD(k0);
-    asm volatile("" ::: "memory"); __builtin_amdgcn_sched_barrier(0);
-    const char* bP = smem + (kt & 1) * 32768;
-    const char* bQ = bP + 16384;
-#pragma unroll
-    for (int s = 0; s < 4; s++) {
-      const int co = ((s * 2 + (lane >> 5)) ^ sw) << 4;
-      const bf16x8 pf0 = *(const bf16x8*)(bP + prow + co), pf1 = *(const bf16x8*)(bP + prow + 4096 + co);
-      const bf16x8 qf0 = *(const bf16x8*)(bQ + qrow + co), qf1 = *(const bf16x8*)(bQ + qrow + 4096 + co);
-      acc[0][0] = __builtin_amdgcn_mfma_f32_32x32x16_bf16(qf0, pf0, acc[0][0], 0, 0, 0);
-      acc[0][1] = __builtin_amdgcn_mfma_f32_32x32x16_bf16(qf1, pf0, acc[0][1], 0, 0, 0);
-      acc[1][0] = __builtin_amdgcn_mfma_f32_32x32x16_bf16(qf0, pf1, acc[1][0], 0, 0, 0);
-      acc[1][1] = __builtin_amdgcn_mfma_f32_32x32x16_bf16(qf1, pf1, acc[1][1], 0, 0, 0);
-    }
-    asm volatile("" ::: "memory"); __builtin_amdgcn_sched_barrier(0);
-    SWRITE(smem + ((kt + 1) & 1) * 32768);
+  for (int kt = 0; kt < nk; kt += 2) {
+    GLOAD_B(min(kt + 2, nk - 1) << 6);
+    PIN();
+    COMPUTE(smem);
+    PIN();
+    SWRITE_A(smem + 32768);
     __syncthreads();
-  }
-#undef GLOAD
-#undef SWRITE
+    GLOAD_A(min(kt + 3, nk - 1) << 6);
+    PIN();
+    COMPUTE(smem + 32768);
+    PIN();
+    SWRITE_B(smem);
+    __syncthreads();
+  }
+#undef GLOAD_A
+#undef GLOAD_B
+#undef SWRITE_A
+#undef SWRITE_B
+#undef COMPUTE
 }
 
 DEV void gemm_mainloop64(const u16* P, int ldp, const u16* Q, int ldq, int K, char* smem, f32x16 (&acc)[2], const int tid_) {
@@ -143,35 +156,47 @@
   const int sw = (lane >> 1) & 7;
   const int prow = (wm * 32 + (lane & 31)) * 128;
   const int qrow = (wn * 64 + (lane & 31)) * 128;
-  uint4 p0, p1, q0, q1, q2, q3;
-#define GLOAD(k0) do { p0 = *(const uint4*)(pg + (k0)); p1 = *(const uint4*)(pg + sp + (k0)); \
-                       q0 = *(const uint4*)(qg + (k0)); q1 = *(const uint4*)(qg + sq + (k0)); q2 = *(const uint4*)(qg + 2 * sq + (k0)); q3 = *(const uint4*)(qg + 3 * sq + (k0)); } while (0)
-#define SWRITE(base) do { char* b_ = (base) + soff; *(uint4*)(b_) = p0; *(uint4*)(b_ + 4096) = p1; \
-                          *(uint4*)(b_ + 16384) = q0; *(uint4*)(b_ + 20480) = q1; *(uint4*)(b_ + 24576) = q2; *(uint4*)(b_ + 28672) = q3; } while (0)
-  GLOAD(0);
-  SWRITE(smem);
+  uint4 a0, a1, a4, a5, a6, a7, b0, b1, b4, b5, b6, b7;
+#define GLOAD_A(k0) do { a0 = *(const uint4*)(pg + (k0)); a1 = *(const uint4*)(pg + sp + (k0)); \
+                         a4 = *(const uint4*)(qg + (k0)); a5 = *(const uint4*)(qg + sq + (k0)); a6 = *(const uint4*)(qg + 2 * sq + (k0)); a7 = *(const uint4*)(qg + 3 * sq + (k0)); } while (0)
+#define GLOAD_B(k0) do { b0 = *(const uint4*)(pg + (k0)); b1 = *(const uint4*)(pg + sp + (k0)); \
+                         b4 = *(const uint4*)(qg + (k0)); b5 = *(const uint4*)(qg + sq + (k0)); b6 = *(const uint4*)(qg + 2 * sq + (k0)); b7 = *(const uint4*)(qg + 3 * sq + (k0)); } while (0)
+#define SWRITE_A(base) do { char* b_ = (base) + soff; *(uint4*)(b_) = a0; *(uint4*)(b_ + 4096) = a1; \
+                            *(uint4*)(b_ + 16384) = a4; *(uint4*)(b_ + 20480) = a5; *(uint4*)(b_ + 24576) = a6; *(uint4*)(b_ + 28672) = a7; } while (0)
+#define SWRITE_B(base) do { char* b_ = (base) + soff; *(uint4*)(b_) = b0; *(uint4*)(b_ + 4096) = b1; \
+                            *(uint4*)(b_ + 16384) = b4; *(uint4*)(b_ + 20480) = b5; *(uint4*)(b_ + 24576) = b6; *(uint4*)(b_ + 28672) = b7; } while (0)
+#define COMPUTE(base) do { const char* bP = (base); const char* bQ = bP + 16384; \
+    _Pragma("unroll") for (int s = 0; s < 4; s++) { \
+      const int co = ((s * 2 + (lane >> 5)) ^ sw) << 4; \
+      const bf16x8 pf0 = *(const bf16x8*)(bP + prow + co); \
+      const bf16x8 qf0 = *(const bf16x8*)(bQ + qrow + co), qf1 = *(const bf16x8*)(bQ + qrow + 4096 + co); \
+      acc[0] = __builtin_amdgcn_mfma_f32_32x32x16_bf16(qf0, pf0, acc[0], 0, 0, 0); \
+      acc[1] = __builtin_amdgcn_mfma_f32_32x32x16_bf16(qf1, pf0, acc[1], 0, 0, 0); } } while (0)
+  const int nk = K >> 6;
+  GLOAD_A(0);
+  SWRITE_A(smem);
+  GLOAD_A(64);
   __syncthreads();
-  const int nk = K >> 6;
-  for (int kt = 0; kt < nk; kt++) {
-    const int k0 = min(kt + 1, nk - 1) << 6;
-    GLOAD(k0);
-    asm volatile("" ::: "memory"); __builtin_amdgcn_sched_barrier(0);
-    const char* bP = smem + (kt & 1) * 32768;
-    const char* bQ = bP + 16384;
-#pragma unroll
-    for (int s = 0; s < 4; s++) {
-      const int co = ((s * 2 + (lane >> 5)) ^ sw) << 4;
-      const bf16x8 pf0 = *(const bf16x8*)(bP + prow + co);
-      const bf16x8 qf0 = *(const bf16x8*)(bQ + qrow + co), qf1 = *(const bf16x8*)(bQ + qrow + 4096 + co);
-      acc[0] = __builtin_amdgcn_mfma_f32_32x32x16_bf16(qf0, pf0, acc[0], 0, 0, 0);
-      acc[1] = __builtin_amdgcn_mfma_f32_32x32x16_bf16(qf1, pf0, acc[1], 0, 0, 0);
-    }
-    asm volatile("" ::: "memory"); __builtin_amdgcn_sched_barrier(0);
-    SWRITE(smem + ((kt + 1) & 1) * 32768);
+  for (int kt = 0; kt < nk; kt += 2) {
+    GLOAD_B(min(kt + 2, nk - 1) << 6);
+    PIN();
+    COMPUTE(smem);
+    PIN();
+    SWRITE_A(smem + 32768);
     __syncthreads();
-  }
-#undef GLOAD
-#undef SWRITE
+    GLOAD_A(min(kt + 3, nk - 1) << 6);
+    PIN();
+    COMPUTE(smem + 32768);
+    PIN();
+    SWRITE_B(smem);
+    __syncthreads();
+  }
+#undef GLOAD_A
+#undef GLOAD_B
+#undef SWRITE_A
+#undef SWRITE_B
+#undef COMPUTE
+#undef PIN
 }
 
 DEV void acc_zero(f32x16 (&acc)[2][2]) {
@@ -210,18 +235,18 @@
   {
     const int n = t & 31, kk = t >> 5;
 #pragma unroll
-    for (int p = 0; p < 8; p++) {
+    for (int p = 0; p < 16; p++) {
       const int k = kk + p * 8;
       tile[k * 33 + n] = src[(size_t)(k0 + k) * ldsrc + n0 + n];
     }
   }
   __syncthreads();
   {
-    const int k = t & 63, nn = t >> 6;
+    const int k2 = (t & 63) * 2, nn = t >> 6;
 #pragma unroll
     for (int p = 0; p < 8; p++) {
       const int n2 = nn + p * 4;
-      dst[(size_t)(drow0 + n2) * lddst + k0 + k] = f2bf(tile[k * 33 + n2]);
+      *(unsigned*)(dst + (size_t)(drow0 + n2) * lddst + k0 + k2) = pack2(tile[k2 * 33 + n2], tile[(k2 + 1) * 33 + n2]);
     }
   }
   __syncthreads();
@@ -230,7 +255,7 @@
 DEV void phase_prep(const Params& p, char* smem, const int tid_) {
   const int t = TIDX;
   constexpr int N_MOD = 192;
-  constexpr int T_IN = 3920, T_UQ = 144, T_UKV = 128, T_BR = 768, T_OUT = 512, T_CV = 512;
+  constexpr int T_IN = 1960, T_UQ = 72, T_UKV = 64, T_BR = 384, T_OUT = 256, T_CV = 256;
   constexpr int T_L = T_IN + T_UQ + T_UKV + T_BR + T_OUT + T_CV;
   constexpr int N_TC = 2 * T_L;
   constexpr int N_SG = 64, N_KC = 1024;
@@ -276,34 +301,34 @@
       int r = ti % T_L;
       const float* src; u16* dst; int ldsrc, lddst, k0, n0, drow;
       if (r < T_IN) {
-        const int nt = r >> 4, kt = r & 15;
-        src = p.w_in + (size_t)l * 1024 * 7840; ldsrc = 7840; k0 = kt * 64; n0 = nt * 32;
+        const int nt = r >> 3, kt = r & 7;
+        src = p.w_in + (size_t)l * 1024 * 7840; ldsrc = 7840; k0 = kt * 128; n0 = nt * 32;
         dst = (u16*)(p.ws + O_WIN) + (size_t)l * 7936 * 1024; lddst = 1024;
         drow = (n0 < 4224) ? n0 : (n0 == 4224 ? 7808 : n0 - 32);
       } else if ((r -= T_IN) < T_UQ) {
-        const int nt = r / 6, kt = r % 6;
-        src = p.w_uq + (size_t)l * 384 * 768; ldsrc = 768; k0 = kt * 64; n0 = nt * 32;
+        const int nt = r / 3, kt = r % 3;
+        src = p.w_uq + (size_t)l * 384 * 768; ldsrc = 768; k0 = kt * 128; n0 = nt * 32;
         dst = (u16*)(p.ws + O_WUQ) + (size_t)l * 768 * 384; lddst = 384; drow = n0;
       } else if ((r -= T_UQ) < T_UKV) {
-        const int nt = r >> 2, kt = r & 3;
-        src = p.w_ukv + (size_t)l * 256 * 1024; ldsrc = 1024; k0 = kt * 64; n0 = nt * 32;
+        const int nt = r >> 1, kt = r & 1;
+        src = p.w_ukv + (size_t)l * 256 * 1024; ldsrc = 1024; k0 = kt * 128; n0 = nt * 32;
         dst = (u16*)(p.ws + O_WUKV) + (size_t)l * 1024 * 256; lddst = 256;
         const int hh = n0 >> 7, jj = n0 & 127;
         drow = (jj < 64) ? (hh * 64 + jj) : (512 + hh * 64 + jj - 64);
       } else if ((r -= T_UKV) < T_BR) {
-        const int kb = r >> 8, r2 = r & 255;
-        const int nt = r2 >> 3, kt = r2 & 7;
-        src = p.w_branch + (size_t)(l * 3 + kb) * 512 * 1024; ldsrc = 1024; k0 = kt * 64; n0 = nt * 32;
+        const int kb = r >> 7, r2 = r & 127;
+        const int nt = r2 >> 2, kt = r2 & 3;
+        src = p.w_branch + (size_t)(l * 3 + kb) * 512 * 1024; ldsrc = 1024; k0 = kt * 128; n0 = nt * 32;
         dst = (u16*)(p.ws + O_WBR) + (size_t)(l * 3 + kb) * 1024 * 512; lddst = 512; drow = n0;
       } else if ((r -= T_BR) < T_OUT) {
-        const int nt = r >> 4, kt = r & 15;
-        src = p.w_out + (size_t)l * 1024 * 1024; ldsrc = 1024; k0 = kt * 64; n0 = nt * 32;
+        const int nt = r >> 3, kt = r & 7;
+        src = p.w_out + (size_t)l * 1024 * 1024; ldsrc = 1024; k0 = kt * 128; n0 = nt * 32;
         dst = (u16*)(p.ws + O_WOUT) + (size_t)l * 1024 * 1024; lddst = 1024; drow = n0;
       } else {
         r -= T_OUT;
-        const int b = r >> 6, r2 = r & 63;
-        const int nt = r2 >> 2, kt = r2 & 3;
-        src = p.cache_na_v + (size_t)(b * 2 + l) * 256 * 512; ldsrc = 512; k0 = kt * 64; n0 = nt * 32;
+        const int b = r >> 5, r2 = r & 31;
+        const int nt = r2 >> 1, kt = r2 & 1;
+        src = p.cache_na_v + (size_t)(b * 2 + l) * 256 * 512; ldsrc = 512; k0 = kt * 128; n0 = nt * 32;
         dst = (u16*)(p.ws + O_VTC) + (size_t)(l * 8 + b) * 512 * 256; lddst = 256; drow = n0;
       }
       tconv_tile(src, ldsrc, k0, n0, dst, lddst, drow, (float*)smem, tid_);
@@ -360,8 +385,8 @@
   }
 }
 
-DEV void phase_in(const Params& p, int l, int s, char* smem, const int tid_) {
-  const int xcd = blockIdx.x & 7, lb = blockIdx.x >> 3, nb = gridDim.x >> 3;
+DEV void phase_in(const Params& p, int l, int s, char* smem, const int tid_, const int vid_) {
+  const int nb = gridDim.x >> 3, xcd = vid_ / nb, lb = vid_ % nb;
   const u16* H = (const u16*)(p.ws + O_H);
   const u16* W = (const u16*)(p.ws + O_WIN) + (size_t)l * 7936 * 1024;
   u16* QNA = (u16*)(p.ws + O_QNA); u16* KNA = (u16*)(p.ws + O_KNA); u16* VTNA = (u16*)(p.ws + O_VTNA);
@@ -457,22 +482,23 @@
 
 DEV void phase_rows(const Params& p, int l, int s, char* smem, const int tid_) {
   const int t = TIDX, lane = t & 63, wave = t >> 6;
-  u16* DQ = (u16*)(p.ws + O_DQ); const u16* DKV = (const u16*)(p.ws + O_DKV); const float* KRF = (const float*)(p.ws + O_KRF);
+  const u16* DQ = (const u16*)(p.ws + O_DQ); const u16* DKV = (const u16*)(p.ws + O_DKV); const float* KRF = (const float*)(p.ws + O_KRF);
   u16* CKV = (u16*)(p.ws + O_CKV); u16* KR = (u16*)(p.ws + O_KR); u16* GVT = (u16*)(p.ws + O_GVT);
-  const int n_row = 2048, n_ln = 64, n_cache = (s == 1) ? 512 : 0;
+  const int n_row = 2048, n_ln = 256, n_cache = (s == 1) ? 512 : 0;
   const int total = n_row + n_ln + n_cache;
   for (int item = blockIdx.x; item < total; item += gridDim.x) {
     if (item < n_row) {
       const int tl = item * 4 + wave;
       {
-        u16* r = DQ + (size_t)tl * 384;
+        const u16* r = DQ + (size_t)tl * 384;
+        u16* ro = (u16*)(p.ws + O_DQN) + (size_t)tl * 384;
         float v[6]; float ss = 0.f;
 #pragma unroll
         for (int i = 0; i < 6; i++) { v[i] = bf2f(r[i * 64 + lane]); ss += v[i] * v[i]; }
         ss = wave_sum(ss);
         const float rstd = rsqrtf(ss * (1.f / 384.f) + 1e-6f);
 #pragma unroll
-        for (int i = 0; i < 6; i++) r[i * 64 + lane] = f2bf(v[i] * rstd * p.q_norm[l * 384 + i * 64 + lane]);
+        for (int i = 0; i < 6; i++) ro[i * 64 + lane] = f2bf(v[i] * rstd * p.q_norm[l * 384 + i * 64 + lane]);
       }
       {
         float a, b, c, d;
@@ -505,19 +531,24 @@
         }
       }
     } else if (item < n_row + n_ln) {
-      const int chunk = item - n_row;
-      u16* g = GVT + (size_t)chunk * 512 * 128;
-      const int q = t & 127, half = t >> 7;
+      const int it = item - n_row, chunk = it >> 2, slab = it & 3;
+      u16* g = GVT + (size_t)chunk * 512 * 128 + slab * 32;
+      const int q = t & 31, part = t >> 5;
+      float v[64];
       float sum = 0.f, sq = 0.f;
-      for (int c = half * 256; c < half * 256 + 256; c++) { const float v = bf2f(g[c * 128 + q]); sum += v; sq += v * v; }
+#pragma unroll
+      for (int c = 0; c < 64; c++) { v[c] = bf2f(g[(part * 64 + c) * 128 + q]); sum += v[c]; sq += v[c] * v[c]; }
       float* red = (float*)smem;
-      red[(half * 2 + 0) * 128 + q] = sum; red[(half * 2 + 1) * 128 + q] = sq;
+      red[(part * 2 + 0) * 32 + q] = sum; red[(part * 2 + 1) * 32 + q] = sq;
       __syncthreads();
-      sum = red[q] + red[256 + q]; sq = red[128 + q] + red[384 + q];
+      sum = 0.f; sq = 0.f;
+#pragma unroll
+      for (int pp = 0; pp < 8; pp++) { sum += red[(pp * 2 + 0) * 32 + q]; sq += red[(pp * 2 + 1) * 32 + q]; }
       const float mu = sum * (1.f / 512.f);
       const float var = fmaxf(sq * (1.f / 512.f) - mu * mu, 0.f);
       const float rstd = rsqrtf(var + 1e-6f);
-      for (int c = half * 256; c < half * 256 + 256; c++) { const float v = bf2f(g[c * 128 + q]); g[c * 128 + q] = f2bf((v - mu) * rstd); }
+#pragma unroll
+      for (int c = 0; c < 64; c++) g[(part * 64 + c) * 128 + q] = f2bf((v[c] - mu) * rstd);
       __syncthreads();
     } else {
       const int rowi = (item - n_row - n_ln) * 4 + wave;
@@ -756,7 +787,7 @@
       });
     } else if (item < n_att + n_sgu + n_q) {
       const int it = item - n_att - n_sgu, m = it / 6, n = it % 6;
-      const u16* DQ = (const u16*)(p.ws + O_DQ) + (size_t)m * 128 * 384;
+      const u16* DQ = (const u16*)(p.ws + O_DQN) + (size_t)m * 128 * 384;
       const u16* W = (const u16*)(p.ws + O_WUQ) + (size_t)l * 768 * 384 + (size_t)n * 128 * 384;
       u16* QM = (u16*)(p.ws + O_H);
       f32x16 acc[2][2];
@@ -797,8 +828,8 @@
   }
 }
 
-DEV void phase_merge(const Params& p, int l, int s, char* smem, const int tid_) {
-  const int xcd = blockIdx.x & 7, lb = blockIdx.x >> 3, nb = gridDim.x >> 3;
+DEV void phase_merge(const Params& p, int l, int s, char* smem, const int tid_, const int vid_) {
+  const int nb = gridDim.x >> 3, xcd = vid_ / nb, lb = vid_ % nb;
   const u16* GATES = (const u16*)(p.ws + O_GATES);
   u16* MG = (u16*)(p.ws + O_H);
   const int lane = TIDX & 63, w = TIDX >> 6, wm = w >> 1, wn = w & 1;
@@ -844,8 +875,8 @@
   }
 }
 
-DEV void phase_out(const Params& p, int l, int s, char* smem, const int tid_) {
-  const int xcd = blockIdx.x & 7, lb = blockIdx.x >> 3, nb = gridDim.x >> 3;
+DEV void phase_out(const Params& p, int l, int s, char* smem, const int tid_, const int vid_) {
+  const int nb = gridDim.x >> 3, xcd = vid_ / nb, lb = vid_ % nb;
   const u16* MG = (const u16*)(p.ws + O_H);
   const float* MOD = (const float*)(p.ws + O_MOD);
   for (int li = lb; li < 64; li += nb) {
@@ -909,7 +940,7 @@
 
 __device__ __forceinline__ XcdBarrier xcd_barrier_post(unsigned* bar, volatile LAS unsigned* st) {
     XcdBarrier b; b.bar = bar; b.x = xb_xcc_id(); b.st = st;
-    if ((int)threadIdx.x == 0) (void)xb_add(&bar[XB_XCNT(b.x)], 1u);
+    if ((int)threadIdx.x == 0) st[2] = xb_add(&bar[XB_XCNT(b.x)], 1u);
     return b;
 }
 __device__ __forceinline__ void xcd_barrier_complete(unsigned* bar, unsigned x, unsigned& nloc, unsigned& nx) {
@@ -956,24 +987,24 @@
 }
 
 
-DEV void run_phase(const Params& p, int ph, int l, int s, char* smem) {
+DEV void run_phase(const Params& p, int ph, int l, int s, char* smem, const int vid_) {
   const int tid_ = tid_opaque();
   switch (ph) {
     case 0: phase_prep(p, smem, tid_); break;
     case 1: phase_h(p, l, s, tid_); break;
-    case 2: phase_in(p, l, s, smem, tid_); break;
+    case 2: phase_in(p, l, s, smem, tid_, vid_); break;
     case 3: phase_rows(p, l, s, smem, tid_); break;
     case 4: phase_mix(p, l, s, smem, tid_); break;
     case 5: phase_mla(p, l, s, smem, tid_); break;
-    case 6: phase_merge(p, l, s, smem, tid_); break;
-    case 7: phase_out(p, l, s, smem, tid_); break;
+    case 6: phase_merge(p, l, s, smem, tid_, vid_); break;
+    case 7: phase_out(p, l, s, smem, tid_, vid_); break;
     default: phase_final(p, tid_); break;
   }
 }
 
 __global__ void __launch_bounds__(256, 2) phase_kernel(Params p, int ph, int l, int s) {
   __shared__ __attribute__((aligned(16))) char smem[65536];
-  run_phase(p, ph, l, s, smem);
+  run_phase(p, ph, l, s, smem, blockIdx.x);
 }
 
 __global__ void __launch_bounds__(256, 2) mega_kernel(Params p) {
@@ -983,16 +1014,28 @@
   __syncthreads();
   XcdBarrier xb = xcd_barrier_post((unsigned*)(p.ws + O_BAR), (volatile LAS unsigned*)&xb_words);
   if (p.ws == nullptr) cg::this_grid().sync();
+  int vid = blockIdx.x;
 #pragma unroll 1
   for (int step = 0; step < 30; step++) {
     int ph, l = 0, s = 0;
     if (step == 0) ph = 0;
     else if (step == 29) ph = 8;
     else { const int q = (step - 1) / 7; ph = 1 + (step - 1) % 7; l = q >> 1; s = q & 1; }
-    run_phase(p, ph, l, s, smem);
-    if (ph == PROBE_DUP || ph == PROBE_DUP2) { xcd_barrier(xb); run_phase(p, ph, l, s, smem); }
+    run_phase(p, ph, l, s, smem, vid);
+    if (ph == PROBE_DUP || ph == PROBE_DUP2) { xcd_barrier(xb); run_phase(p, ph, l, s, smem, vid); }
     if (PROBE_SYNC) xcd_barrier(xb);
     if (step < 29) xcd_barrier(xb);
+    if (step == 0) {
+      if (threadIdx.x == 0) {
+        unsigned base = 0;
+        for (unsigned j = 0; j < 16; ++j) { const unsigned c = xb_ld(&xb.bar[XB_XCNT(j)]); if (j < xb.x) base += c; }
+        unsigned v = base + xb_words.z;
+        if (v >= gridDim.x) v = blockIdx.x;
+        xb_words.w = v;
+      }
+      __syncthreads();
+      vid = (int)xb_words.w;
+    }
   }
 }
 
```
